# Kernel optimization log

Hardware: AMD Instinct MI355X
Metric: run time of the kernel (lower is better)

The kernel has to match this reference:

```python
"""Hybrid streaming-encoder block (one trunk layer).

Hymba-style meta tokens are prepended, then each layer applies a pre-RMSNorm
parallel token-mixing sub-layer with two branches computed from one combined input
projection:
  A) differential attention (Diff-Transformer) with ALiBi and the block-causal chunk mask,
  B) forgetting attention (FoX) with per-head data-dependent forget gates and a per-frame causal mask.
Each branch is projected to D_MODEL, and the two are merged by per-channel sigmoid gates
computed from the normalised input (Griffin-style). One output projection and a residual add
follow. Next comes a pre-RMSNorm SwiGLU FFN with a residual add, then a final RMSNorm.
Meta tokens are dropped at the end.

Input  x: (BATCH, SEQ, D_MODEL) float32
Output  : (BATCH, SEQ, D_MODEL)
"""
import math
import jax, jax.numpy as jnp
from jax import lax
import numpy as np

D_MODEL = 2048
BATCH = 4
SEQ = 8192
DEPTH = 1

CHUNK = 64
N_META = 16
Q_BLOCK = 128
N_DIFF_HEADS = 4
DIFF_HEAD_DIM = 128
DIFF_WIDTH = N_DIFF_HEADS * 2 * DIFF_HEAD_DIM
N_FOX_HEADS = 8
FOX_HEAD_DIM = 128
FOX_WIDTH = N_FOX_HEADS * FOX_HEAD_DIM
D_FF = -(-8 * D_MODEL // (3 * 256)) * 256
RMS_EPS = 1e-6
SUBLN_EPS = 1e-5
SPLIT_SIZES = [DIFF_WIDTH, DIFF_WIDTH, DIFF_WIDTH, FOX_WIDTH, FOX_WIDTH, FOX_WIDTH,
               N_FOX_HEADS, D_MODEL, D_MODEL]
SPLIT_OFFSETS = np.cumsum(SPLIT_SIZES)[:-1].tolist()
N_IN_COLS = int(sum(SPLIT_SIZES))


def _rms_norm(x, g, eps):
    xf = x.astype(jnp.float32)
    y = xf * lax.rsqrt(jnp.mean(xf * xf, axis=-1, keepdims=True) + eps)
    return (y * g.astype(jnp.float32)).astype(x.dtype)


def _chunk_id(pos):
    return jnp.where(pos < N_META, 0, 1 + (pos - N_META) // CHUNK)


def _alibi_slopes(n):
    return jnp.asarray([2.0 ** (-8.0 * (i + 1) / n) for i in range(n)], dtype=jnp.float32)


def _diff_attention(q, k, v, lam, slopes, pos):
    b, l = q.shape[0], q.shape[1]
    n_blk = l // Q_BLOCK
    key_chunk = _chunk_id(pos)
    q_blk = jnp.moveaxis(q.reshape(b, n_blk, Q_BLOCK, N_DIFF_HEADS, 2, DIFF_HEAD_DIM), 1, 0)
    pos_blk = pos.reshape(n_blk, Q_BLOCK)
    scale = DIFF_HEAD_DIM ** -0.5

    def one_block(args):
        qi, pi = args
        s = jnp.einsum("bqhcd,bkhcd->bhcqk", qi, k).astype(jnp.float32) * scale
        dist = jnp.abs(pi[:, None] - pos[None, :]).astype(jnp.float32)
        s = s - slopes[:, None, None, None] * dist
        visible = key_chunk[None, :] <= _chunk_id(pi)[:, None]
        p = jax.nn.softmax(jnp.where(visible, s, -jnp.inf), axis=-1)
        w = p[:, :, 0] - lam * p[:, :, 1]
        return jnp.einsum("bhqk,bkhe->bqhe", w.astype(v.dtype), v)

    o = lax.map(one_block, (q_blk, pos_blk))
    return jnp.moveaxis(o, 0, 1).reshape(b, l, N_DIFF_HEADS, 2 * DIFF_HEAD_DIM)


def _forgetting_attention(q, k, v, log_f, pos):
    b, l = q.shape[0], q.shape[1]
    n_blk = l // Q_BLOCK
    cum = jnp.moveaxis(jnp.cumsum(log_f, axis=1), 2, 1)
    q_blk = jnp.moveaxis(q.reshape(b, n_blk, Q_BLOCK, N_FOX_HEADS, FOX_HEAD_DIM), 1, 0)
    c_blk = jnp.moveaxis(cum.reshape(b, N_FOX_HEADS, n_blk, Q_BLOCK), 2, 0)
    pos_blk = pos.reshape(n_blk, Q_BLOCK)
    scale = FOX_HEAD_DIM ** -0.5

    def one_block(args):
        qi, ci, pi = args
        s = (jnp.einsum("bqhd,bkhd->bhqk", qi, k).astype(jnp.float32) * scale
             + (ci[:, :, :, None] - cum[:, :, None, :]))
        visible = pos[None, :] <= pi[:, None]
        p = jax.nn.softmax(jnp.where(visible, s, -jnp.inf), axis=-1)
        return jnp.einsum("bhqk,bkhd->bqhd", p.astype(v.dtype), v)

    o = lax.map(one_block, (q_blk, c_blk, pos_blk))
    return jnp.moveaxis(o, 0, 1).reshape(b, l, N_FOX_HEADS * FOX_HEAD_DIM)


def _hybrid_layer(h, pos, slopes, lambda_init, g_mix, w_in, lambda_q1, lambda_k1, lambda_q2,
                  lambda_k2, g_subln, b_f, w_branch_a, w_branch_f, w_out, g_ffn, w_gate,
                  w_up, w_down):
    b, l, _ = h.shape
    u = _rms_norm(h, g_mix, RMS_EPS)
    z = u @ w_in
    qa, ka, va, qf, kf, vf, zf, za_gate, zf_gate = jnp.split(z, SPLIT_OFFSETS, axis=-1)

    lam = (jnp.exp(jnp.sum(lambda_q1.astype(jnp.float32) * lambda_k1.astype(jnp.float32)))
           - jnp.exp(jnp.sum(lambda_q2.astype(jnp.float32) * lambda_k2.astype(jnp.float32)))
           + lambda_init)
    oa = _diff_attention(qa.reshape(b, l, N_DIFF_HEADS, 2, DIFF_HEAD_DIM),
                         ka.reshape(b, l, N_DIFF_HEADS, 2, DIFF_HEAD_DIM),
                         va.reshape(b, l, N_DIFF_HEADS, 2 * DIFF_HEAD_DIM),
                         lam, slopes, pos)
    oa = (_rms_norm(oa, g_subln, SUBLN_EPS) * (1.0 - lambda_init)).reshape(b, l, DIFF_WIDTH)

    log_f = jax.nn.log_sigmoid(zf.astype(jnp.float32) + b_f.astype(jnp.float32))
    of = _forgetting_attention(qf.reshape(b, l, N_FOX_HEADS, FOX_HEAD_DIM),
                               kf.reshape(b, l, N_FOX_HEADS, FOX_HEAD_DIM),
                               vf.reshape(b, l, N_FOX_HEADS, FOX_HEAD_DIM),
                               log_f, pos)

    merged = jax.nn.sigmoid(za_gate) * (oa @ w_branch_a) + jax.nn.sigmoid(zf_gate) * (of @ w_branch_f)
    h = h + merged @ w_out

    v2 = _rms_norm(h, g_ffn, RMS_EPS)
    h = h + (jax.nn.silu(v2 @ w_gate) * (v2 @ w_up)) @ w_down
    return h


def setup_inputs(seed: int = 0) -> dict:
    key = jax.random.key(seed)
    ks = jax.random.split(key, 20)
    f32 = jnp.float32

    def nrm(k, shape, scale):
        return jax.random.normal(k, shape, f32) * scale

    return {
        "x": nrm(ks[0], (BATCH, SEQ, D_MODEL), 1.0),
        "meta": nrm(ks[1], (N_META, D_MODEL), 1.0),
        "g_mix": 1.0 + nrm(ks[2], (DEPTH, D_MODEL), 0.02),
        "w_in": nrm(ks[3], (DEPTH, D_MODEL, N_IN_COLS), D_MODEL ** -0.5),
        "lambda_q1": nrm(ks[4], (DEPTH, DIFF_HEAD_DIM), 0.1),
        "lambda_k1": nrm(ks[5], (DEPTH, DIFF_HEAD_DIM), 0.1),
        "lambda_q2": nrm(ks[6], (DEPTH, DIFF_HEAD_DIM), 0.1),
        "lambda_k2": nrm(ks[7], (DEPTH, DIFF_HEAD_DIM), 0.1),
        "g_subln": 1.0 + nrm(ks[8], (DEPTH, 2 * DIFF_HEAD_DIM), 0.02),
        "b_f": jax.random.uniform(ks[9], (DEPTH, N_FOX_HEADS), f32, 1.0, 4.0),
        "w_branch_a": nrm(ks[10], (DEPTH, DIFF_WIDTH, D_MODEL), DIFF_WIDTH ** -0.5),
        "w_branch_f": nrm(ks[11], (DEPTH, FOX_WIDTH, D_MODEL), FOX_WIDTH ** -0.5),
        "w_out": nrm(ks[12], (DEPTH, D_MODEL, D_MODEL), D_MODEL ** -0.5),
        "g_ffn": 1.0 + nrm(ks[13], (DEPTH, D_MODEL), 0.02),
        "w_gate": nrm(ks[14], (DEPTH, D_MODEL, D_FF), D_MODEL ** -0.5),
        "w_up": nrm(ks[15], (DEPTH, D_MODEL, D_FF), D_MODEL ** -0.5),
        "w_down": nrm(ks[16], (DEPTH, D_FF, D_MODEL), D_FF ** -0.5),
        "g_final": 1.0 + nrm(ks[17], (D_MODEL,), 0.02),
    }


def reference(x, meta, g_mix, w_in, lambda_q1, lambda_k1, lambda_q2, lambda_k2, g_subln, b_f,
              w_branch_a, w_branch_f, w_out, g_ffn, w_gate, w_up, w_down, g_final):
    b, s, _ = x.shape
    l_real = s + N_META
    l_pad = -(-l_real // Q_BLOCK) * Q_BLOCK
    h = jnp.concatenate([jnp.broadcast_to(meta[None].astype(x.dtype), (b, N_META, D_MODEL)), x], axis=1)
    h = jnp.pad(h, ((0, 0), (0, l_pad - l_real), (0, 0)))
    pos = jnp.arange(l_pad, dtype=jnp.int32)
    slopes = _alibi_slopes(N_DIFF_HEADS)
    for i in range(DEPTH):
        lambda_init = 0.8 - 0.6 * math.exp(-0.3 * i)
        h = _hybrid_layer(h, pos, slopes, lambda_init, g_mix[i], w_in[i], lambda_q1[i],
                          lambda_k1[i], lambda_q2[i], lambda_k2[i], g_subln[i], b_f[i],
                          w_branch_a[i], w_branch_f[i], w_out[i], g_ffn[i], w_gate[i],
                          w_up[i], w_down[i])
    h = _rms_norm(h, g_final, RMS_EPS)
    return h[:, N_META:N_META + s]
```

## Files before the change

### kernel.hip

```cpp
#include <hip/hip_runtime.h>
#include <hip/hip_cooperative_groups.h>
#include <cstdio>
#include <cstdint>
namespace cg = cooperative_groups;

#ifndef REP_PHASE
#define REP_PHASE -1
#endif
#ifndef ONE_LAUNCH
#define ONE_LAUNCH 1
#endif

typedef unsigned short bf16_t;
typedef short bf16x8 __attribute__((ext_vector_type(8)));
typedef short s16x4 __attribute__((ext_vector_type(4)));
typedef float f32x4 __attribute__((ext_vector_type(4)));
typedef float f32x16 __attribute__((ext_vector_type(16)));
typedef unsigned u32x4 __attribute__((ext_vector_type(4)));
typedef unsigned u32x2 __attribute__((ext_vector_type(2)));

constexpr int DM = 2048, NBATCH = 4, SEQ = 8192, NMETA = 16;
constexpr int VPAD = 48;
constexpr int LB = 8256;
constexpr int M = NBATCH * SEQ;
constexpr int MQ = M + 64;
constexpr int NINC = 10248;
constexpr int N1 = 10240;
constexpr int DFF = 5632, N5 = 2 * DFF;
constexpr int NHD = 48;

constexpr size_t SZ_W1T = (size_t)N1 * DM * 2, SZ_WAT = (size_t)DM * 1024 * 2, SZ_WOT = (size_t)DM * DM * 2, SZ_W5T = (size_t)N5 * DM * 2, SZ_WDT = (size_t)DM * DFF * 2;
constexpr size_t WS_W1T = 0, WS_WAT = WS_W1T + SZ_W1T, WS_WFT = WS_WAT + SZ_WAT, WS_WOT = WS_WFT + SZ_WAT, WS_W5T = WS_WOT + SZ_WOT, WS_WDT = WS_W5T + SZ_W5T;
constexpr size_t WS_RA = WS_WDT + SZ_WDT;
constexpr size_t SZ_RA = (size_t)MQ * DM * 2;
constexpr size_t WS_RB = WS_RA + SZ_RA;
constexpr size_t SZ_RB = (size_t)NHD * MQ * 128 * 2;
constexpr size_t WS_RG = WS_RB + SZ_RB;
constexpr size_t SZ_RG = (size_t)M * 4096 * 2;
constexpr size_t WS_RSTD1 = WS_RG + SZ_RG, WS_SSQ2 = WS_RSTD1 + (size_t)MQ * 4, WS_SSQ3 = WS_SSQ2 + (size_t)M * 4;
constexpr size_t WS_LOGF = WS_SSQ3 + (size_t)M * 4, WS_CUM = WS_LOGF + (size_t)32 * LB * 4;
constexpr size_t WS_SCR = WS_CUM + (size_t)32 * LB * 4;
constexpr size_t WS_KSQ = WS_SCR + (size_t)256 * 262144;
constexpr size_t WS_QCTR = WS_KSQ + (size_t)16 * MQ * 4;
constexpr size_t WS_END = WS_QCTR + 256;
constexpr int LDS_BYTES = 131072;

namespace pg8 {
#define PG8_LAS __attribute__((address_space(3)))
constexpr int BM = 256, BK = 64, HALF = 128, HTB = HALF * BK * 2, STAGE_BYTES = 8 * HTB, NXCD = 8, WGM = 8;
__host__ __device__ __forceinline__ int lds_byte(int r, int c) { const int st = (r >> 4) * 2 + (c >> 5), rr = r & 15, cc = c & 31, ob = rr * 64 + cc * 2; return st * 1024 + (ob ^ (((ob >> 9) & 1) << 5)); }
__host__ __device__ __forceinline__ void stage_rc(int b, int& R, int& C) { const int st = b / 1024, sb = b % 1024, swz = sb ^ (((sb >> 9) & 1) << 5); R = (st >> 1) * 16 + swz / 64; C = (st & 1) * 32 + (swz % 64) / 2; }
__host__ __device__ __forceinline__ int perm32(int rho) { const int n = rho >> 4, i = rho & 15; return 8 * (i >> 2) + 4 * n + (i & 3); }
struct Unit { int pm, pn; };
struct Gemm { const bf16_t* A; const bf16_t* Bt; int M, N, K; };
struct StaticOrder {
    int nM, nN, nwg, G, c;
    __host__ __device__ void init(int M_, int N_, int G_, int c_) { nM = M_ / BM; nN = N_ / BM; nwg = nM * nN; G = G_; c = c_; }
    __host__ __device__ bool next(int i, Unit& u) const {
        const long L = (long)i * G + c; if (L >= nwg) return false;
        int wgid = (int)L; { const int q = nwg / NXCD, r = nwg % NXCD, xcd = wgid % NXCD, off = wgid / NXCD; wgid = (xcd < r ? xcd * (q + 1) : r * (q + 1) + (xcd - r) * q) + off; }
        const int nig = WGM * nN, gid = wgid / nig, fm = gid * WGM, gsz = (nM - fm) < WGM ? (nM - fm) : WGM;
        u.pm = fm + ((wgid % nig) % gsz); u.pn = (wgid % nig) / gsz; return true;
    }
    __device__ __forceinline__ void a_ready(const Unit&) const {}
    __device__ __forceinline__ void done(const Unit&) const {}
};
__device__ __forceinline__ unsigned cvt_pk_bf16(float lo, float hi) { unsigned r; asm volatile("v_cvt_pk_bf16_f32 %0, %1, %2" : "=v"(r) : "v"(lo), "v"(hi)); return r; }

template <class Epi, class Sched>
__device__ __forceinline__ void gemm_phase(PG8_LAS unsigned char* lds, const Gemm g, const Sched& S, const Epi& E, const int tid) {
    const int wid = __builtin_amdgcn_readfirstlane(tid >> 6), lane = tid & 63, wr = wid >> 2, wc = wid & 3, fr = lane & 15, fq = lane >> 4;
    const int K = g.K, nt = K / BK;
    unsigned voffA[2], voffB[2];
#pragma unroll
    for (int i = 0; i < 2; ++i) { int R, C; stage_rc(tid * 16 + i * 8192, R, C); const int Rb = Epi::PERM ? ((R & ~31) + perm32(R & 31)) : R;
        voffA[i] = (unsigned)(R * K + C) * 2u; voffB[i] = (unsigned)(Rb * K + C) * 2u; }
    const size_t kstep = (size_t)(BK * 2);
    const size_t hstep = (size_t)HALF * K * 2;
    const size_t tstep = 2 * hstep;
    const unsigned ldsw = (unsigned)wid * 1024u;
    const int aoff = lds_byte(wr * 64 + fr, fq * 8), boff = lds_byte(wc * 32 + fr, fq * 8);
#define PG8_SA(b, h) (((b) * 2 + (h)) * HTB)
#define PG8_SB(b, h) ((4 + (b) * 2 + (h)) * HTB)
#define PG8_STAGE(bufoff, gbase, voff) do { _Pragma("unroll") for (int _i = 0; _i < 2; ++_i) \
        __builtin_amdgcn_global_load_lds((const unsigned*)((const char*)(gbase) + (voff)[_i]), (PG8_LAS unsigned*)(lds + (bufoff) + ldsw + _i * 8192), 16, 0, 0); } while (0)
#define PG8_LDA(dst, b, h) do { _Pragma("unroll") for (int m = 0; m < 4; ++m) _Pragma("unroll") for (int k = 0; k < 2; ++k) dst[m][k] = *(const PG8_LAS bf16x8*)(lds + PG8_SA(b, h) + aoff + m * 2048 + k * 1024); } while (0)
#define PG8_LDB(dst, b, h) do { _Pragma("unroll") for (int n = 0; n < 2; ++n) _Pragma("unroll") for (int k = 0; k < 2; ++k) dst[n][k] = *(const PG8_LAS bf16x8*)(lds + PG8_SB(b, h) + boff + n * 2048 + k * 1024); } while (0)
#define PG8_MMA(ai, bj, At, Bt) do { __builtin_amdgcn_s_setprio(1); _Pragma("unroll") for (int m = 0; m < 4; ++m) _Pragma("unroll") for (int n = 0; n < 2; ++n) _Pragma("unroll") for (int k = 0; k < 2; ++k) \
        acc[ai][bj][m][n] = __builtin_amdgcn_mfma_f32_16x16x32_bf16(Bt[n][k], At[m][k], acc[ai][bj][m][n], 0, 0, 0); __builtin_amdgcn_s_setprio(0); } while (0)
#define PG8_WAIT_V(n) asm volatile("s_waitcnt vmcnt(" #n ")" ::: "memory")
#define PG8_WAIT_L(n) asm volatile("s_waitcnt lgkmcnt(" #n ")" ::: "memory")
#define PG8_BAR __builtin_amdgcn_s_barrier()
#define PG8_SCHED __builtin_amdgcn_sched_barrier(0)
    Unit cur, nxt; int ui = 0;
    if (!S.next(0, cur)) return;
    f32x4 acc[2][2][4][2];
#pragma unroll
    for (int a = 0; a < 2; ++a)
#pragma unroll
        for (int b = 0; b < 2; ++b)
#pragma unroll
            for (int m = 0; m < 4; ++m)
#pragma unroll
                for (int n = 0; n < 2; ++n) acc[a][b][m][n] = (f32x4){0.f, 0.f, 0.f, 0.f};
    bf16x8 At[4][2], B0[2][2], B1[2][2];
    const char* cA = (const char*)g.A + (size_t)cur.pm * tstep; const char* cB = (const char*)g.Bt + (size_t)cur.pn * tstep;
    S.a_ready(cur);
    PG8_STAGE(PG8_SB(0, 0), cB, voffB); PG8_STAGE(PG8_SA(0, 0), cA, voffA); PG8_STAGE(PG8_SB(0, 1), cB + hstep, voffB); PG8_STAGE(PG8_SA(0, 1), cA + hstep, voffA);
    if (wr == 1) PG8_BAR;
    PG8_WAIT_V(4); PG8_BAR;
    PG8_STAGE(PG8_SB(1, 0), cB + kstep, voffB); PG8_STAGE(PG8_SA(1, 0), cA + kstep, voffA); PG8_STAGE(PG8_SB(1, 1), cB + hstep + kstep, voffB);
    PG8_WAIT_V(6); PG8_BAR;
    for (;;) {
        const bool has_next = S.next(ui + 1, nxt);
        const char* nA = has_next ? (const char*)g.A + (size_t)nxt.pm * tstep : cA; const char* nB = has_next ? (const char*)g.Bt + (size_t)nxt.pn * tstep : cB;
        for (int t = 0; t < nt; t += 2) {
            const bool last = (t == nt - 2);
            const char* a1 = cA + (size_t)(t + 1) * kstep;
            const char* a2 = last ? nA : cA + (size_t)(t + 2) * kstep; const char* b2 = last ? nB : cB + (size_t)(t + 2) * kstep;
            const char* a3 = a2 + kstep; const char* b3 = b2 + kstep;
            if (last && has_next) S.a_ready(nxt);
            PG8_LDB(B0, 0, 0); PG8_SCHED; PG8_LDA(At, 0, 0); PG8_STAGE(PG8_SA(1, 1), a1 + hstep, voffA);
            PG8_WAIT_L(8); PG8_BAR; PG8_WAIT_L(0); PG8_MMA(0, 0, At, B0); PG8_BAR; PG8_SCHED;
            PG8_LDB(B1, 0, 1); PG8_STAGE(PG8_SB(0, 0), b2, voffB);
            PG8_BAR; PG8_WAIT_L(0); PG8_MMA(0, 1, At, B1); PG8_BAR;
            PG8_LDA(At, 0, 1); PG8_STAGE(PG8_SA(0, 0), a2, voffA);
            PG8_BAR; PG8_WAIT_L(0); PG8_MMA(1, 0, At, B0); PG8_BAR; PG8_SCHED;
            PG8_STAGE(PG8_SB(0, 1), b2 + hstep, voffB);
            PG8_WAIT_V(6); PG8_BAR; PG8_MMA(1, 1, At, B1); PG8_BAR;
            PG8_LDB(B0, 1, 0); PG8_SCHED; PG8_LDA(At, 1, 0); PG8_STAGE(PG8_SA(0, 1), a2 + hstep, voffA);
            PG8_WAIT_L(8); PG8_BAR; PG8_WAIT_L(0); PG8_MMA(0, 0, At, B0); PG8_BAR; PG8_SCHED;
            PG8_LDB(B1, 1, 1); PG8_STAGE(PG8_SB(1, 0), b3, voffB);
            PG8_BAR; PG8_WAIT_L(0); PG8_MMA(0, 1, At, B1); PG8_BAR;
            PG8_LDA(At, 1, 1); PG8_STAGE(PG8_SA(1, 0), a3, voffA);
            PG8_BAR; PG8_WAIT_L(0); PG8_MMA(1, 0, At, B0); PG8_BAR; PG8_SCHED;
            PG8_STAGE(PG8_SB(1, 1), b3 + hstep, voffB);
            PG8_WAIT_V(6); PG8_BAR; PG8_MMA(1, 1, At, B1); PG8_BAR;
        }
        E(acc, cur, wr, wc, fr, fq); S.done(cur);
        if (!has_next) break;
#pragma unroll
        for (int a = 0; a < 2; ++a)
#pragma unroll
            for (int b = 0; b < 2; ++b)
#pragma unroll
                for (int m = 0; m < 4; ++m)
#pragma unroll
                    for (int n = 0; n < 2; ++n) acc[a][b][m][n] = (f32x4){0.f, 0.f, 0.f, 0.f};
        cur = nxt; cA = nA; cB = nB; ++ui;
    }
    PG8_WAIT_V(0);
    if (wr == 0) PG8_BAR;
    PG8_BAR;
#undef PG8_SA
#undef PG8_SB
#undef PG8_STAGE
#undef PG8_LDA
#undef PG8_LDB
#undef PG8_MMA
#undef PG8_WAIT_V
#undef PG8_WAIT_L
#undef PG8_BAR
#undef PG8_SCHED
}
}

__device__ __forceinline__ int fresh_lane() { int l; asm volatile("v_mbcnt_lo_u32_b32 %0, -1, 0\n\tv_mbcnt_hi_u32_b32 %0, -1, %0" : "=v"(l)); return l; }
__device__ __forceinline__ float bf2f(unsigned short b) { return __uint_as_float(((unsigned)b) << 16); }
__device__ __forceinline__ float sigmoidf_(float x) { return __builtin_amdgcn_rcpf(1.0f + __builtin_amdgcn_exp2f(-1.4426950408889634f * x)); }
__device__ __forceinline__ u32x4 pack8u(f32x4 a, f32x4 b) { u32x4 w = {pg8::cvt_pk_bf16(a[0], a[1]), pg8::cvt_pk_bf16(a[2], a[3]), pg8::cvt_pk_bf16(b[0], b[1]), pg8::cvt_pk_bf16(b[2], b[3])}; return w; }
__device__ __forceinline__ void unpack8(u32x4 w, f32x4& a, f32x4& b) {
    a = (f32x4){__uint_as_float(w.x << 16), __uint_as_float(w.x & 0xffff0000u), __uint_as_float(w.y << 16), __uint_as_float(w.y & 0xffff0000u)};
    b = (f32x4){__uint_as_float(w.z << 16), __uint_as_float(w.z & 0xffff0000u), __uint_as_float(w.w << 16), __uint_as_float(w.w & 0xffff0000u)};
}
__device__ __forceinline__ float wave_sum(float v) {
#pragma unroll
    for (int o = 32; o >= 1; o >>= 1) v += __shfl_xor(v, o);
    return v;
}

typedef f32x4 Acc[2][2][4][2];
struct Epi1 { static constexpr bool PERM = true;
    bf16_t* QKV; bf16_t* GATES; const float* rstd; float* KSQ;
    __device__ __forceinline__ void operator()(const Acc& acc, const pg8::Unit& u, int wr, int wc, int fr, int fq) const {
        const int row0 = u.pm * 256 + wr * 64 + fr;
        if (u.pn < 24) {
            const bool iskh = (u.pn >= 4 && u.pn < 8) || (u.pn >= 16 && u.pn < 20);
            const int ks0 = u.pn < 8 ? 2 * u.pn - 8 : 2 * u.pn - 32 + 8;
#pragma unroll
            for (int ai = 0; ai < 2; ++ai)
#pragma unroll
                for (int m = 0; m < 4; ++m) { const int row = row0 + ai * 128 + m * 16; const float rs = rstd[row];
#pragma unroll
                    for (int bj = 0; bj < 2; ++bj) { bf16_t* dst = QKV + ((size_t)(2 * u.pn + bj) * MQ + row) * 128 + wc * 32 + 8 * fq;
                        const f32x4 v0 = acc[ai][bj][m][0] * rs, v1 = acc[ai][bj][m][1] * rs;
                        *(u32x4*)dst = pack8u(v0, v1);
                        if (iskh) { float ss = (v0[0] * v0[0] + v0[1] * v0[1]) + (v0[2] * v0[2] + v0[3] * v0[3]) + (v1[0] * v1[0] + v1[1] * v1[1]) + (v1[2] * v1[2] + v1[3] * v1[3]);
                            ss += __shfl_xor(ss, 16); ss += __shfl_xor(ss, 32);
                            if (fq == 0) unsafeAtomicAdd(KSQ + (size_t)(ks0 + bj) * MQ + row, ss); } } }
        } else {
            const int colb = (u.pn - 24) * 256 + wc * 32 + 8 * fq;
#pragma unroll
            for (int ai = 0; ai < 2; ++ai)
#pragma unroll
                for (int m = 0; m < 4; ++m) { const int row = row0 + ai * 128 + m * 16; const float rs = rstd[row];
#pragma unroll
                    for (int bj = 0; bj < 2; ++bj) { f32x4 v0 = acc[ai][bj][m][0] * rs, v1 = acc[ai][bj][m][1] * rs;
#pragma unroll
                        for (int j = 0; j < 4; ++j) { v0[j] = sigmoidf_(v0[j]); v1[j] = sigmoidf_(v1[j]); }
                        *(u32x4*)(GATES + (size_t)row * 4096 + colb + bj * 128) = pack8u(v0, v1); } }
        }
    }
};
struct Epi3a { static constexpr bool PERM = true;
    float* TMP; const bf16_t* GATES;
    __device__ __forceinline__ void operator()(const Acc& acc, const pg8::Unit& u, int wr, int wc, int fr, int fq) const {
        const int row0 = u.pm * 256 + wr * 64 + fr, col0 = u.pn * 256 + wc * 32 + 8 * fq;
#pragma unroll
        for (int ai = 0; ai < 2; ++ai)
#pragma unroll
            for (int m = 0; m < 4; ++m) { const int row = row0 + ai * 128 + m * 16;
#pragma unroll
                for (int bj = 0; bj < 2; ++bj) { const int col = col0 + bj * 128; f32x4 g0, g1; unpack8(*(const u32x4*)(GATES + (size_t)row * 4096 + col), g0, g1);
                    float* d = TMP + (size_t)row * DM + col; *(f32x4*)d = acc[ai][bj][m][0] * g0; *(f32x4*)(d + 4) = acc[ai][bj][m][1] * g1; } }
    }
};
struct Epi3b { static constexpr bool PERM = true;
    const float* TMP; const bf16_t* GATES; bf16_t* MERGED;
    __device__ __forceinline__ void operator()(const Acc& acc, const pg8::Unit& u, int wr, int wc, int fr, int fq) const {
        const int row0 = u.pm * 256 + wr * 64 + fr, col0 = u.pn * 256 + wc * 32 + 8 * fq;
#pragma unroll
        for (int ai = 0; ai < 2; ++ai)
#pragma unroll
            for (int m = 0; m < 4; ++m) { const int row = row0 + ai * 128 + m * 16;
#pragma unroll
                for (int bj = 0; bj < 2; ++bj) { const int col = col0 + bj * 128; f32x4 g0, g1; unpack8(*(const u32x4*)(GATES + (size_t)row * 4096 + 2048 + col), g0, g1);
                    const float* s = TMP + (size_t)row * DM + col; const f32x4 t0 = *(const f32x4*)s, t1 = *(const f32x4*)(s + 4);
                    *(u32x4*)(MERGED + (size_t)row * DM + col) = pack8u(t0 + acc[ai][bj][m][0] * g0, t1 + acc[ai][bj][m][1] * g1); } }
    }
};
struct Epi4 { static constexpr bool PERM = true;
    const float* x; float* out; bf16_t* H1B; float* ssq;
    __device__ __forceinline__ void operator()(const Acc& acc, const pg8::Unit& u, int wr, int wc, int fr, int fq) const {
        const int row0 = u.pm * 256 + wr * 64 + fr, col0 = u.pn * 256 + wc * 32 + 8 * fq;
#pragma unroll
        for (int ai = 0; ai < 2; ++ai)
#pragma unroll
            for (int m = 0; m < 4; ++m) { const int row = row0 + ai * 128 + m * 16; const size_t orow = (size_t)row; float ss = 0.f;
#pragma unroll
                    for (int bj = 0; bj < 2; ++bj) { const int col = col0 + bj * 128; const float* xs = x + orow * DM + col;
                        const f32x4 h0 = *(const f32x4*)xs + acc[ai][bj][m][0], h1 = *(const f32x4*)(xs + 4) + acc[ai][bj][m][1];
                        float* d = out + orow * DM + col; *(f32x4*)d = h0; *(f32x4*)(d + 4) = h1;
                        *(u32x4*)(H1B + (size_t)row * DM + col) = pack8u(h0, h1);
                        ss += (h0[0] * h0[0] + h0[1] * h0[1]) + (h0[2] * h0[2] + h0[3] * h0[3]) + (h1[0] * h1[0] + h1[1] * h1[1]) + (h1[2] * h1[2] + h1[3] * h1[3]); }
                    ss += __shfl_xor(ss, 16); ss += __shfl_xor(ss, 32);
                    if (fq == 0) unsafeAtomicAdd(ssq + row, ss); }
    }
};
struct Epi5 { static constexpr bool PERM = true;
    const float* ssq; bf16_t* ACT;
    __device__ __forceinline__ void operator()(const Acc& acc, const pg8::Unit& u, int wr, int wc, int fr, int fq) const {
        const int row0 = u.pm * 256 + wr * 64 + fr, col0 = u.pn * 128 + wc * 32 + 8 * fq;
#pragma unroll
        for (int ai = 0; ai < 2; ++ai)
#pragma unroll
            for (int m = 0; m < 4; ++m) { const int row = row0 + ai * 128 + m * 16; const float rs = __builtin_amdgcn_rsqf(ssq[row] * (1.0f / 2048.0f) + 1e-6f);
                f32x4 o[2];
#pragma unroll
                for (int n = 0; n < 2; ++n) { const f32x4 g = acc[ai][0][m][n] * rs, up = acc[ai][1][m][n] * rs;
#pragma unroll
                    for (int j = 0; j < 4; ++j) o[n][j] = g[j] * sigmoidf_(g[j]) * up[j]; }
                *(u32x4*)(ACT + (size_t)row * DFF + col0) = pack8u(o[0], o[1]); }
    }
};
struct Epi6 { static constexpr bool PERM = true;
    float* out; float* ssq;
    __device__ __forceinline__ void operator()(const Acc& acc, const pg8::Unit& u, int wr, int wc, int fr, int fq) const {
        const int row0 = u.pm * 256 + wr * 64 + fr, col0 = u.pn * 256 + wc * 32 + 8 * fq;
#pragma unroll
        for (int ai = 0; ai < 2; ++ai)
#pragma unroll
            for (int m = 0; m < 4; ++m) { const int row = row0 + ai * 128 + m * 16; const size_t orow = (size_t)row; float ss = 0.f;
#pragma unroll
                    for (int bj = 0; bj < 2; ++bj) { const int col = col0 + bj * 128; float* d = out + orow * DM + col;
                        const f32x4 h0 = *(const f32x4*)d + acc[ai][bj][m][0], h1 = *(const f32x4*)(d + 4) + acc[ai][bj][m][1];
                        *(f32x4*)d = h0; *(f32x4*)(d + 4) = h1;
                        ss += (h0[0] * h0[0] + h0[1] * h0[1]) + (h0[2] * h0[2] + h0[3] * h0[3]) + (h1[0] * h1[0] + h1[1] * h1[1]) + (h1[2] * h1[2] + h1[3] * h1[3]); }
                    ss += __shfl_xor(ss, 16); ss += __shfl_xor(ss, 32);
                    if (fq == 0) unsafeAtomicAdd(ssq + row, ss); }
    }
};

namespace att {
constexpr int D = 128, NW = 8, QBLK = 32, KVBLK = 64, QB = 256;
constexpr int SHM_V = KVBLK * D * 2, SHM_K = KVBLK * D * 2;
constexpr int LDS_WS = 2 * SHM_V + 2 * SHM_K;
constexpr int LDS_TAB = LDS_WS + NW * 64 * 4;
constexpr float SCALE = 0.08838834764831845f;
constexpr float THR = 8.f;
#define KSWZ(row, colB) ((row) * 256 + ((colB) ^ (((row) & 7) << 4)))
#define SBAR() __builtin_amdgcn_sched_barrier(0)
__device__ __forceinline__ int v_st(int k, int c) { const int kk = (k & ~0xC) | ((k & 4) << 1) | ((k & 8) >> 1); return ((kk >> 3) * 4 + (c >> 5)) * 512 + ((kk & 7) * 32 + (c & 31)) * 2; }
__device__ __forceinline__ int v_rd_base(int lane) { return ((lane & 3) << 3) | (((lane >> 2) & 3) << 6) | (((lane >> 4) & 1) << 5) | (((lane >> 5) & 1) << 8); }
constexpr int v_rd_off(int d0, int ks, int half) { return d0 * 512 + ks * 4096 + half * 2048; }
__device__ __forceinline__ int crow(int r, int hi) { return (r & 3) + 8 * (r >> 2) + 4 * hi; }
__device__ __forceinline__ unsigned cvtpk(float lo, float hi) { unsigned r; asm volatile("v_cvt_pk_bf16_f32 %0, %1, %2" : "=v"(r) : "v"(lo), "v"(hi)); return r; }
__device__ __forceinline__ bf16x8 load8(const bf16_t* p) { return *reinterpret_cast<const bf16x8*>(p); }
__device__ __forceinline__ void mask_tile(f32x16& p0, f32x16& p1, int dqe, int dqt, unsigned W, float s2) {
    const float NEG = -__builtin_inff();
#pragma unroll
    for (int r = 0; r < 16; ++r) {
        const int c = (r & 3) + 8 * (r >> 2);
        const int a0 = c - dqt, a1 = c + 32 - dqt;
        p0[r] -= s2 * (float)(a0 > 0 ? a0 : 0);
        p1[r] -= s2 * (float)(a1 > 0 ? a1 : 0);
        if ((unsigned)(dqe - c) >= W) p0[r] = NEG;
        if ((unsigned)(dqe - c - 32) >= W) p1[r] = NEG;
    }
}
__device__ __forceinline__ void partialSM(f32x16& p0, f32x16& p1, float& m_reg, float& mn, float& alpha, bool& skip) {
    float pmax = p0[0]; for (int r = 1; r < 16; ++r) pmax = fmaxf(pmax, p0[r]); for (int r = 0; r < 16; ++r) pmax = fmaxf(pmax, p1[r]);
    { auto rr = __builtin_amdgcn_permlane32_swap(__float_as_uint(pmax), __float_as_uint(pmax), false, false);
      pmax = fmaxf(__uint_as_float(rr[0]), __uint_as_float(rr[1])); }
    constexpr float C2 = 1.4426950408889634f * SCALE;
    skip = __all((pmax - m_reg) * C2 < -150.f);
    if (skip) { mn = m_reg; alpha = 1.f; return; }
    if (__builtin_expect(__all((pmax - m_reg) * SCALE <= THR), 1)) { mn = m_reg; alpha = 1.f; }
    else { mn = fmaxf(m_reg, pmax); alpha = __builtin_amdgcn_exp2f((m_reg - mn) * C2); m_reg = mn; }
    const float mnL = -mn * C2;
    for (int r = 0; r < 16; ++r) p0[r] = fmaf(p0[r], C2, mnL); for (int r = 0; r < 16; ++r) p1[r] = fmaf(p1[r], C2, mnL);
    for (int r = 0; r < 16; ++r) p0[r] = __builtin_amdgcn_exp2f(p0[r]);
}
__device__ __forceinline__ void finishSM(f32x16& p0, f32x16& p1, float alpha, float& l_reg, bf16x8& pa0, bf16x8& pa1, bf16x8& pa2, bf16x8& pa3) {
    for (int r = 0; r < 16; ++r) p1[r] = __builtin_amdgcn_exp2f(p1[r]);
    float ps = 0; for (int r = 0; r < 16; ++r) ps += p0[r]; for (int r = 0; r < 16; ++r) ps += p1[r];
    { auto rr = __builtin_amdgcn_permlane32_swap(__float_as_uint(ps), __float_as_uint(ps), false, false);
      ps = __uint_as_float(rr[0]) + __uint_as_float(rr[1]); }
    l_reg = l_reg * alpha + ps;
#define PK4(P, B_, OUT) do { unsigned a0 = cvtpk(P[B_+0], P[B_+1]), a1 = cvtpk(P[B_+2], P[B_+3]);                          \
        unsigned b0 = cvtpk(P[B_+4], P[B_+5]), b1 = cvtpk(P[B_+6], P[B_+7]);                                             \
        auto r0 = __builtin_amdgcn_permlane32_swap(a0, b0, false, false); auto r1 = __builtin_amdgcn_permlane32_swap(a1, b1, false, false); \
        u32x4 w = {r0[0], r1[0], r0[1], r1[1]}; OUT = *reinterpret_cast<bf16x8*>(&w); } while (0)
    PK4(p0, 0, pa0); PK4(p0, 8, pa1); PK4(p1, 0, pa2); PK4(p1, 8, pa3);
#undef PK4
}
template <int KB>
__device__ __forceinline__ void qkt(f32x16& p0, f32x16& p1, const char* K_lds, int r32, int hi, const bf16x8* qr) {
    p0 = f32x16{}; p1 = f32x16{};
    const char* kb[4];
#pragma unroll
    for (int dd = 0; dd < 4; ++dd) kb[dd] = K_lds + KB * SHM_K + KSWZ(r32, (dd * 16 + hi * 8) * 2);
#pragma unroll
    for (int d0 = 0; d0 < 8; ++d0) { const char* a = kb[d0 & 3] + (d0 >> 2) * 128;
        bf16x8 b0 = *reinterpret_cast<const bf16x8*>(a);
        bf16x8 b1 = *reinterpret_cast<const bf16x8*>(a + 32 * 256);
        p0 = __builtin_amdgcn_mfma_f32_32x32x16_bf16(b0, qr[d0], p0, 0, 0, 0);
        p1 = __builtin_amdgcn_mfma_f32_32x32x16_bf16(b1, qr[d0], p1, 0, 0, 0); }
}
template <int VB>
__device__ __forceinline__ void pv_tile(f32x16* o, int vb0, bf16x8 pa0, bf16x8 pa1, bf16x8 pa2, bf16x8 pa3) {
#define TRRD(dst, off) asm volatile("ds_read_b64_tr_b16 %0, %1 offset:%2" : "=&v"(dst) : "v"(vb0), "i"(off) : "memory")
#define PV_D0(d0) do { s16x4 l0, l1, l2, l3, h0, h1, h2, h3; constexpr int b_ = VB * SHM_V + v_rd_off(d0, 0, 0); \
        TRRD(l0, b_); TRRD(h0, b_ + 2048); TRRD(l1, b_ + 4096); TRRD(h1, b_ + 6144); TRRD(l2, b_ + 8192); TRRD(h2, b_ + 10240); TRRD(l3, b_ + 12288); TRRD(h3, b_ + 14336); \
        asm volatile("s_waitcnt lgkmcnt(0)" ::: "memory"); SBAR();   \
        o[d0] = __builtin_amdgcn_mfma_f32_32x32x16_bf16(pa0, (bf16x8){l0[0], l0[1], l0[2], l0[3], h0[0], h0[1], h0[2], h0[3]}, o[d0], 0, 0, 0);   \
        o[d0] = __builtin_amdgcn_mfma_f32_32x32x16_bf16(pa1, (bf16x8){l1[0], l1[1], l1[2], l1[3], h1[0], h1[1], h1[2], h1[3]}, o[d0], 0, 0, 0);   \
        o[d0] = __builtin_amdgcn_mfma_f32_32x32x16_bf16(pa2, (bf16x8){l2[0], l2[1], l2[2], l2[3], h2[0], h2[1], h2[2], h2[3]}, o[d0], 0, 0, 0);   \
        o[d0] = __builtin_amdgcn_mfma_f32_32x32x16_bf16(pa3, (bf16x8){l3[0], l3[1], l3[2], l3[3], h3[0], h3[1], h3[2], h3[3]}, o[d0], 0, 0, 0); } while (0)
    PV_D0(0); PV_D0(1); PV_D0(2); PV_D0(3);
#undef PV_D0
#undef TRRD
}
struct Blk { const bf16_t* Q; const bf16_t* K; const bf16_t* V; const bf16_t* K0; const bf16_t* V0; bf16_t* O; int P0; int mode; float s2; };
struct Seam { bf16x8 qr[8]; bf16x8 st_v0, st_v1, st_k0, st_k1; };
#define ROW(p, k0, rr) ((p) + (size_t)((k0) + (rr)) * D + sc)
#define VMW() asm volatile("s_waitcnt vmcnt(0)" ::: "memory")
#define VMWN(n) asm volatile("s_waitcnt vmcnt(%0)" :: "i"(n) : "memory")
#define SLOAD_H(Kp, Vp, k0) do { S.st_v0 = load8(ROW(Vp, k0, sr)); S.st_v1 = load8(ROW(Vp, k0, 32 + sr));              \
                         S.st_k0 = load8(ROW(Kp, k0, sr)); S.st_k1 = load8(ROW(Kp, k0, 32 + sr)); } while (0)
#define SWRITE_HK(bf) do { *(bf16x8*)(K_lds + (bf) * SHM_K + kws) = S.st_k0; *(bf16x8*)(K_lds + (bf) * SHM_K + kws + 32 * 256) = S.st_k1; } while (0)
#define SWRITE_HV(bf) do { *(bf16x8*)(V_lds + (bf) * SHM_V + vst0) = S.st_v0; *(bf16x8*)(V_lds + (bf) * SHM_V + vst1) = S.st_v1; } while (0)
#define SWRITE_H(bf) do { SWRITE_HV(bf); SWRITE_HK(bf); } while (0)
__device__ __forceinline__ void attn_prime(const Blk& cur, char* lds, Seam& S, const int tid) {
    const int wid = __builtin_amdgcn_readfirstlane(tid >> 6), lane = tid & 63, r32 = lane & 31, hi = lane >> 5;
    for (int d0 = 0; d0 < 8; ++d0) S.qr[d0] = load8(cur.Q + (size_t)(wid * QBLK + r32) * D + d0 * 16 + hi * 8);
}
__device__ __forceinline__ void attn_block(const Blk& cur, const bf16_t* nxtQ, char* lds, Seam& S, float lam, float* scrT, float* scrD, const float* g_subln, const int tid, const int j_lo) {
    const int wid = __builtin_amdgcn_readfirstlane(tid >> 6), lane = tid & 63, r32 = lane & 31, hi = lane >> 5;
    const int NT = (cur.P0 + QB - 1) / KVBLK + 1 - j_lo;
    const int qlo = cur.P0 + wid * QBLK;
    const int qt4 = qlo + r32 - 4 * hi;
    const bool isdiff = cur.mode != 0;
    char* V_lds = lds; char* K_lds = lds + 2 * SHM_V;
    float* ws = (float*)(lds + LDS_WS) + wid * 64; float* li_l = ws, * al_l = ws + 32;
    float m_reg = ((const float*)(lds + LDS_TAB))[qlo + r32] - 226.27417f, l_reg = 0; f32x16 o[4] = {};
    const int sr = tid >> 4, sc = (tid & 15) * 8, vst0 = v_st(sr, sc), vst1 = v_st(32 + sr, sc), kws = KSWZ(sr, sc * 2);
    const int vb0 = (int)(uintptr_t)V_lds + v_rd_base(lane);
    const bf16_t* Kh = cur.K; const bf16_t* Vh = cur.V;
#define RESC(a) do { if (__any((a) < 1.f)) { if (hi == 0) al_l[r32] = (a); asm volatile("s_waitcnt lgkmcnt(0)" ::: "memory");              \
                     for (int d_ = 0; d_ < 4; ++d_) for (int r = 0; r < 16; ++r) o[d_][r] *= al_l[crow(r, hi)]; } } while (0)
#define KBASE(t) ((j_lo + (t)) * KVBLK)
#define BIAS(P0_, P1_, t) do { int h_ = hi; asm volatile("" : "+v"(h_)); const float* tb_ = (const float*)(lds + LDS_TAB) + (4 * h_ + KBASE(t));         \
        _Pragma("unroll") for (int i_ = 0; i_ < 4; ++i_) { const f32x4 b0_ = *(const f32x4*)(tb_ + 8 * i_), b1_ = *(const f32x4*)(tb_ + 32 + 8 * i_); \
            _Pragma("unroll") for (int j_ = 0; j_ < 4; ++j_) { P0_[4 * i_ + j_] += b0_[j_]; P1_[4 * i_ + j_] += b1_[j_]; } } } while (0)
#define MASKT(P0_, P1_, t) do { const int kb_ = KBASE(t); BIAS(P0_, P1_, t); if (kb_ + KVBLK - 1 > qlo || kb_ == 0) { int q_ = qt4; asm volatile("" : "+v"(q_)); const int qt_ = q_ + 4 * hi, qe_ = isdiff ? (qt_ | 63) : qt_;      \
            mask_tile(P0_, P1_, qe_ - kb_ - 4 * hi, q_ - kb_, (unsigned)(qe_ - 47), cur.s2); } } while (0)
#define SEAM_K0() do { VMWN(8); SWRITE_HK(0); SBAR(); } while (0)
    f32x16 pA0, pA1, pB0, pB1; float mnA, mnB, alA, alB; bf16x8 pa0, pa1, pa2, pa3; bool skA, skB;
    { const bf16_t* kp = j_lo == 0 ? cur.K0 : Kh + (size_t)j_lo * KVBLK * D; const bf16_t* vp = j_lo == 0 ? cur.V0 : Vh + (size_t)j_lo * KVBLK * D;
      SLOAD_H(kp, vp, 0); VMW(); SWRITE_H(0); SBAR(); }
    if (NT > 1) { SLOAD_H(Kh, Vh, KBASE(1)); }
    __syncthreads();
    SBAR(); qkt<0>(pA0, pA1, K_lds, r32, hi, S.qr);
    MASKT(pA0, pA1, 0); partialSM(pA0, pA1, m_reg, mnA, alA, skA);
    if (NT > 1) { VMW(); SWRITE_H(1); }
    __syncthreads();
#define HALF_STEP(PX0, PX1, mnX, alX, skX, PY0, PY1, alY, skY, t, KB, VB, SB_) do {                                                      \
        SBAR(); qkt<KB>(PX0, PX1, K_lds, r32, hi, S.qr);                                             \
        if (!(skY)) finishSM(PY0, PY1, alY, l_reg, pa0, pa1, pa2, pa3); SBAR();                                               \
        if ((t) + 1 < NT) { SLOAD_H(Kh, Vh, KBASE((t) + 1)); SBAR(); }                                               \
        if (!(skY)) pv_tile<VB>(o, vb0, pa0, pa1, pa2, pa3); MASKT(PX0, PX1, (t)); partialSM(PX0, PX1, m_reg, mnX, alX, skX);                                        \
        __syncthreads();                                                                                                      \
        if ((t) + 1 < NT) { VMW(); SWRITE_H(SB_); }                                                                          \
        RESC(alX); __syncthreads(); } while (0)
    for (int t = 1; t + 1 < NT; t += 2) {
        HALF_STEP(pB0, pB1, mnB, alB, skB, pA0, pA1, alA, skA, t, 1, 0, 0);
        HALF_STEP(pA0, pA1, mnA, alA, skA, pB0, pB1, alB, skB, t + 1, 0, 1, 1);
    }
    const bool even = (NT & 1) == 0;
    if (even) { SBAR(); qkt<1>(pB0, pB1, K_lds, r32, hi, S.qr); SBAR(); }
    { int t2 = tid; asm volatile("" : "+v"(t2));
      const int l2 = t2 & 63;
      const unsigned qoff = (unsigned)((wid * QBLK + (l2 & 31)) * D + (l2 >> 5) * 8);
#pragma unroll
      for (int d0 = 0; d0 < 8; ++d0) S.qr[d0] = load8(nxtQ + qoff + d0 * 16); }
    SBAR();
    if (!skA) finishSM(pA0, pA1, alA, l_reg, pa0, pa1, pa2, pa3); SBAR();
    if (!skA) pv_tile<0>(o, vb0, pa0, pa1, pa2, pa3);
    if (even) { MASKT(pB0, pB1, NT - 1); partialSM(pB0, pB1, m_reg, mnB, alB, skB); __syncthreads(); RESC(alB);
        if (!skB) { finishSM(pB0, pB1, alB, l_reg, pa0, pa1, pa2, pa3); SBAR(); pv_tile<1>(o, vb0, pa0, pa1, pa2, pa3); } }
    SBAR();
    int ln = lane; asm volatile("" : "+v"(ln));
    const int r32e = ln & 31;
    if (hi == 0) li_l[r32] = l_reg; asm volatile("s_waitcnt lgkmcnt(0)" ::: "memory");
    float rli[16];
#pragma unroll
    for (int r = 0; r < 16; ++r) rli[r] = __builtin_amdgcn_rcpf(li_l[crow(r, hi)]);
    const int mode = cur.mode;
    if (mode == 0) {
        bf16_t* Ow = cur.O + (size_t)(wid * QBLK) * 1024;
#pragma unroll
        for (int r = 0; r < 16; ++r) { const int orow = crow(r, hi);
#pragma unroll
            for (int d0 = 0; d0 < 4; ++d0) { const float v = o[d0][r] * rli[r]; const float vn = __shfl_xor(v, 1);
                if ((r32e & 1) == 0) *(unsigned*)(Ow + (orow * 1024 + d0 * 32 + r32e)) = cvtpk(v, vn); } }
    } else if (mode == 1) {
        float* T = scrT + (wid * 4096 + ln);
#pragma unroll
        for (int r = 0; r < 16; ++r)
#pragma unroll
            for (int d0 = 0; d0 < 4; ++d0) T[(r * 4 + d0) * 64] = o[d0][r] * rli[r];
    } else {
        const float* T = scrT + (wid * 4096 + ln); float* Dl = scrD + (wid * 4096 + ln);
#pragma unroll
        for (int r = 0; r < 16; ++r)
#pragma unroll
            for (int d0 = 0; d0 < 4; ++d0) o[d0][r] = __hip_atomic_load(T + (r * 4 + d0) * 64, __ATOMIC_RELAXED, __HIP_MEMORY_SCOPE_AGENT) - lam * (o[d0][r] * rli[r]);
        if (mode == 2) {
#pragma unroll
            for (int r = 0; r < 16; ++r)
#pragma unroll
                for (int d0 = 0; d0 < 4; ++d0) Dl[(r * 4 + d0) * 64] = o[d0][r];
        } else {
            bf16_t* Ow = cur.O + (size_t)(wid * QBLK) * 1024;
            float gs0[4], gs1[4];
#pragma unroll
            for (int d0 = 0; d0 < 4; ++d0) { gs0[d0] = g_subln[d0 * 32 + r32e] * 0.8f; gs1[d0] = g_subln[128 + d0 * 32 + r32e] * 0.8f; }
#pragma unroll
            for (int r = 0; r < 16; ++r) { const int orow = crow(r, hi);
                float e0[4]; float ss = 0.f;
#pragma unroll
                for (int d0 = 0; d0 < 4; ++d0) { e0[d0] = __hip_atomic_load(Dl + (r * 4 + d0) * 64, __ATOMIC_RELAXED, __HIP_MEMORY_SCOPE_AGENT); ss += e0[d0] * e0[d0] + o[d0][r] * o[d0][r]; }
                ss += __shfl_xor(ss, 1); ss += __shfl_xor(ss, 2); ss += __shfl_xor(ss, 4); ss += __shfl_xor(ss, 8); ss += __shfl_xor(ss, 16);
                const float rn = __builtin_amdgcn_rsqf(ss * (1.0f / 256.0f) + 1e-5f);
#pragma unroll
                for (int d0 = 0; d0 < 4; ++d0) { const float v0 = e0[d0] * rn * gs0[d0], v1 = o[d0][r] * rn * gs1[d0]; const float v0n = __shfl_xor(v0, 1), v1n = __shfl_xor(v1, 1);
                    if ((r32e & 1) == 0) { *(unsigned*)(Ow + (orow * 1024 + d0 * 32 + r32e)) = cvtpk(v0, v0n); *(unsigned*)(Ow + (orow * 1024 + 128 + d0 * 32 + r32e)) = cvtpk(v1, v1n); } }
                asm volatile("" ::: "memory"); }
        }
    }
    __syncthreads();
#undef RESC
#undef KBASE
#undef BIAS
#undef MASKT
#undef SEAM_K0
#undef HALF_STEP
}
#undef ROW
#undef VMW
#undef VMWN
#undef SLOAD_H
#undef SWRITE_HK
#undef SWRITE_HV
#undef SWRITE_H
}

struct Params { const float* in[18]; float* out; unsigned char* ws; int ph_lo, ph_hi; };

__device__ __forceinline__ void transpose_job(const float* __restrict__ src, int ld, int col0, int nN, int Kdim, bf16_t* __restrict__ dst, int up, const float* __restrict__ scale, float* tile, const int tid) {
    const int nK = Kdim / 64, total = nK * nN;
    f32x4 v[2];
    int t = blockIdx.x;
    if (t < total) { const int k0 = (t / nN) * 64, n0 = (t % nN) * 64;
#pragma unroll
        for (int i = 0; i < 2; ++i) { const int idx = tid + 512 * i, kk = idx >> 4, c4 = idx & 15; v[i] = *(const f32x4*)(src + (size_t)(k0 + kk) * ld + col0 + n0 + c4 * 4) * (scale ? scale[k0 + kk] : 1.0f); } }
    for (; t < total; t += gridDim.x) {
        const int k0 = (t / nN) * 64, n0 = (t % nN) * 64;
#pragma unroll
        for (int i = 0; i < 2; ++i) { const int idx = tid + 512 * i, kk = idx >> 4, c4 = idx & 15;
#pragma unroll
            for (int j = 0; j < 4; ++j) tile[kk * 65 + c4 * 4 + j] = v[i][j]; }
        const int tn = t + gridDim.x;
        if (tn < total) { const int k1 = (tn / nN) * 64, n1 = (tn % nN) * 64;
#pragma unroll
            for (int i = 0; i < 2; ++i) { const int idx = tid + 512 * i, kk = idx >> 4, c4 = idx & 15; v[i] = *(const f32x4*)(src + (size_t)(k1 + kk) * ld + col0 + n1 + c4 * 4) * (scale ? scale[k1 + kk] : 1.0f); } }
        __syncthreads();
        { const int n = tid >> 3, kc = (tid & 7) * 8; f32x4 a, b;
#pragma unroll
            for (int j = 0; j < 4; ++j) { a[j] = tile[(kc + j) * 65 + n]; b[j] = tile[(kc + 4 + j) * 65 + n]; }
            const int drow = (up < 0) ? (n0 + n) : (256 * (n0 >> 7) + (n0 & 127) + up * 128 + n);
            *(u32x4*)(dst + (size_t)drow * Kdim + k0 + kc) = pack8u(a, b); }
        __syncthreads();
    }
}

__global__ void __launch_bounds__(512, 2) fwd_kernel(Params p) {
    extern __shared__ __attribute__((aligned(16))) unsigned char lds[];
    cg::grid_group grid = cg::this_grid();
    const int wid = __builtin_amdgcn_readfirstlane(threadIdx.x >> 6), G = gridDim.x, bx = blockIdx.x;
    unsigned char* ws = p.ws;
    bf16_t* W1T = (bf16_t*)(ws + WS_W1T); bf16_t* WAT = (bf16_t*)(ws + WS_WAT); bf16_t* WFT = (bf16_t*)(ws + WS_WFT); bf16_t* WOT = (bf16_t*)(ws + WS_WOT);
    bf16_t* W5T = (bf16_t*)(ws + WS_W5T); bf16_t* WDT = (bf16_t*)(ws + WS_WDT);
    bf16_t* XB = (bf16_t*)(ws + WS_RA); bf16_t* OA = (bf16_t*)(ws + WS_RA); bf16_t* OF = (bf16_t*)(ws + WS_RA + (size_t)M * 1024 * 2); bf16_t* H1B = (bf16_t*)(ws + WS_RA);
    bf16_t* QKV = (bf16_t*)(ws + WS_RB); float* TMP = (float*)(ws + WS_RB); bf16_t* MERGED = (bf16_t*)(ws + WS_RB + (size_t)M * DM * 4); bf16_t* ACT = (bf16_t*)(ws + WS_RB);
    bf16_t* GATES = (bf16_t*)(ws + WS_RG);
    float* RSTD1 = (float*)(ws + WS_RSTD1); float* SSQ2 = (float*)(ws + WS_SSQ2); float* SSQ3 = (float*)(ws + WS_SSQ3);
    float* LOGF = (float*)(ws + WS_LOGF); float* CUM = (float*)(ws + WS_CUM); float* KSQ = (float*)(ws + WS_KSQ);
    const int lo = p.ph_lo, hi_ = p.ph_hi;
#define IN(k) (lo <= (k) && (k) < hi_)
#define SEAM(k) do { if (IN(k) && IN((k) + 1)) grid.sync(); } while (0)

    for (int rep_ = 0; rep_ < (REP_PHASE == 0 ? 2 : 1); ++rep_) if (IN(0)) {
        if (rep_) grid.sync();
        const int lane = fresh_lane(), tid = wid * 64 + lane;
        float* tile = (float*)lds;
        const float* w_in = p.in[3];
        transpose_job(w_in, NINC, 0, 96, DM, W1T, -1, p.in[2], tile, tid);
        transpose_job(w_in, NINC, 6152, 64, DM, W1T + (size_t)6144 * DM, -1, p.in[2], tile, tid);
        transpose_job(p.in[10], DM, 0, 32, 1024, WAT, -1, nullptr, tile, tid);
        transpose_job(p.in[11], DM, 0, 32, 1024, WFT, -1, nullptr, tile, tid);
        transpose_job(p.in[12], DM, 0, 32, DM, WOT, -1, nullptr, tile, tid);
        transpose_job(p.in[14], DFF, 0, 88, DM, W5T, 0, p.in[13], tile, tid);
        transpose_job(p.in[15], DFF, 0, 88, DM, W5T, 1, p.in[13], tile, tid);
        transpose_job(p.in[16], DM, 0, 32, DFF, WDT, -1, nullptr, tile, tid);
        float* WF = (float*)lds;
        for (int k = tid; k < DM; k += 512) { const float g = p.in[2][k]; const f32x4 a = *(const f32x4*)(w_in + (size_t)k * NINC + 6144), b = *(const f32x4*)(w_in + (size_t)k * NINC + 6148);
#pragma unroll
            for (int j = 0; j < 4; ++j) { WF[j * DM + k] = a[j] * g; WF[(4 + j) * DM + k] = b[j] * g; } }
        __syncthreads();
        const float* x = p.in[0]; const float* meta = p.in[1]; const float* b_f = p.in[9];
        for (int job = bx * 8 + wid; job < M + NMETA; job += G * 8) {
            const bool ismeta = job >= M; const int row = ismeta ? job + VPAD : job;
            const float* src = ismeta ? meta + (size_t)(job - M) * DM : x + (size_t)job * DM;
            f32x4 v[8]; float ss = 0.f; float zf[8];
#pragma unroll
            for (int j = 0; j < 8; ++j) zf[j] = 0.f;
#pragma unroll
            for (int i = 0; i < 8; ++i) { v[i] = *(const f32x4*)(src + i * 256 + lane * 4);
                ss += (v[i][0] * v[i][0] + v[i][1] * v[i][1]) + (v[i][2] * v[i][2] + v[i][3] * v[i][3]); }
#pragma unroll
            for (int i = 0; i < 8; ++i) {
                u32x2 w; w.x = pg8::cvt_pk_bf16(v[i][0], v[i][1]); w.y = pg8::cvt_pk_bf16(v[i][2], v[i][3]);
                *(u32x2*)(XB + (size_t)row * DM + i * 256 + lane * 4) = w;
#pragma unroll
                for (int j = 0; j < 8; ++j) { const f32x4 wv = *(const f32x4*)(WF + j * DM + i * 256 + lane * 4); zf[j] += (v[i][0] * wv[0] + v[i][1] * wv[1]) + (v[i][2] * wv[2] + v[i][3] * wv[3]); } }
            ss = wave_sum(ss);
#pragma unroll
            for (int j = 0; j < 8; ++j) zf[j] = wave_sum(zf[j]);
            const float rs = __builtin_amdgcn_rsqf(ss * (1.0f / 2048.0f) + 1e-6f);
            if (lane == 0) { RSTD1[row] = rs; if (!ismeta) { SSQ2[row] = 0.f; SSQ3[row] = 0.f; } }
            if (lane < 8) { float zz = zf[0];
#pragma unroll
                for (int j = 1; j < 8; ++j) zz = (lane == j) ? zf[j] : zz;
                const float y = zz * rs + b_f[lane];
                const float lf = fminf(y, 0.f) - log1pf(__expf(-fabsf(y)));
                if (!ismeta) { const int b = job >> 13, t = job & (SEQ - 1); LOGF[(size_t)(b * 8 + lane) * LB + 64 + t] = lf; }
                else { const int vp = VPAD + (job - M);
#pragma unroll
                    for (int b = 0; b < NBATCH; ++b) LOGF[(size_t)(b * 8 + lane) * LB + vp] = lf; } }
        }
        for (int i = bx * 512 + tid; i < 16 * MQ; i += G * 512) KSQ[i] = 0.f;
        if (bx == 0 && tid == 0) *(unsigned*)(ws + WS_QCTR) = 0u;
        if (bx == 0) for (int i = tid; i < 32 * VPAD; i += 512) LOGF[(size_t)(i / VPAD) * LB + (i % VPAD)] = 0.f;
        __syncthreads();
    }
    SEAM(0);

    for (int rep_ = 0; rep_ < (REP_PHASE == 1 ? 2 : 1); ++rep_) if (IN(1)) {
        if (rep_) grid.sync();
        const int lane = fresh_lane(), tid = wid * 64 + lane;
        if (bx < 32) {
            const float* srcp = LOGF + (size_t)bx * LB; float* dstp = CUM + (size_t)bx * LB; float* red = (float*)lds;
            const int i0 = tid * 17; float vals[17]; float s = 0.f;
#pragma unroll
            for (int i = 0; i < 17; ++i) { const int k = i0 + i; vals[i] = k < LB ? srcp[k] : 0.f; s += vals[i]; vals[i] = s; }
            float incl = s;
#pragma unroll
            for (int o = 1; o < 64; o <<= 1) { const float t = __shfl_up(incl, o); if (lane >= o) incl += t; }
            if (lane == 63) red[wid] = incl;
            __syncthreads();
            float base = incl - s;
            for (int w = 0; w < wid; ++w) base += red[w];
#pragma unroll
            for (int i = 0; i < 17; ++i) { const int k = i0 + i; if (k < LB) dstp[k] = (base + vals[i]) * 11.313708498984761f; }
            __syncthreads();
        }
        {
            bf16_t* xm = (bf16_t*)lds;
            for (int i = tid; i < 16 * 256; i += 512) *(u32x4*)(xm + (size_t)i * 8) = *(const u32x4*)(XB + (size_t)(M + VPAD) * DM + (size_t)i * 8);
            { const int i = bx * 512 + tid; if (i < 32 * VPAD * 16) { const int sl = i / (VPAD * 16), r = (i / 16) % VPAD, ch = i % 16; const int hd = sl < 16 ? 8 + sl : 16 + sl;
                *(u32x4*)(QKV + ((size_t)hd * MQ + M + r) * 128 + ch * 8) = (u32x4){0u, 0u, 0u, 0u}; } }
            __syncthreads();
            for (int c0 = bx * 16; c0 < 4096; c0 += G * 16) {
#pragma unroll 1
                for (int cc = 0; cc < 2; ++cc) { const int c = c0 + wid * 2 + cc, sl = c >> 7, hd = sl < 16 ? 8 + sl : 16 + sl, n = hd * 128 + (c & 127);
                    f32x4 wa[8];
#pragma unroll
                    for (int q = 0; q < 4; ++q) unpack8(*(const u32x4*)(W1T + (size_t)n * DM + lane * 32 + q * 8), wa[2 * q], wa[2 * q + 1]);
                    float mine = 0.f;
#pragma unroll 1
                    for (int j = 0; j < 16; ++j) { float a = 0.f;
#pragma unroll
                        for (int q = 0; q < 4; ++q) { f32x4 x0, x1; unpack8(*(const u32x4*)(xm + (size_t)j * DM + lane * 32 + q * 8), x0, x1);
                            a += (x0[0] * wa[2 * q][0] + x0[1] * wa[2 * q][1]) + (x0[2] * wa[2 * q][2] + x0[3] * wa[2 * q][3]) + (x1[0] * wa[2 * q + 1][0] + x1[1] * wa[2 * q + 1][1]) + (x1[2] * wa[2 * q + 1][2] + x1[3] * wa[2 * q + 1][3]); }
                        a = wave_sum(a); mine = (lane == j) ? a : mine; }
                    if (lane < 16) { const float v = mine * RSTD1[M + VPAD + lane]; QKV[((size_t)hd * MQ + M + VPAD + lane) * 128 + (c & 127)] = (bf16_t)(pg8::cvt_pk_bf16(v, v) & 0xffffu);
                        if (sl < 8 || (sl >= 16 && sl < 24)) unsafeAtomicAdd(KSQ + (size_t)(sl < 8 ? sl : sl - 8) * MQ + M + VPAD + lane, v * v); } }
            }
            __syncthreads();
        }
        pg8::Gemm g{XB, W1T, M, N1, DM}; pg8::StaticOrder S; S.init(M, N1, G, bx);
        Epi1 E{QKV, GATES, RSTD1, KSQ};
        pg8::gemm_phase<Epi1, pg8::StaticOrder>((PG8_LAS unsigned char*)lds, g, S, E, wid * 64 + fresh_lane());
    }
    SEAM(1);

    for (int rep_ = 0; rep_ < (REP_PHASE == 2 ? 2 : 1); ++rep_) if (IN(2)) {
        if (rep_) grid.sync();
        const int lane = fresh_lane(), tid = wid * 64 + lane;
        float lam;
        { const float* q1 = p.in[4]; const float* k1 = p.in[5]; const float* q2 = p.in[6]; const float* k2 = p.in[7];
          float s1 = q1[lane] * k1[lane] + q1[lane + 64] * k1[lane + 64], s2 = q2[lane] * k2[lane] + q2[lane + 64] * k2[lane + 64];
          s1 = wave_sum(s1); s2 = wave_sum(s2); lam = __expf(s1) - __expf(s2) + 0.2f; lam = __uint_as_float(__builtin_amdgcn_readfirstlane(__float_as_uint(lam))); }
        const float* g_subln = p.in[8];
        float* scrT = (float*)(ws + WS_SCR + (size_t)bx * 262144); float* scrD = scrT + 32768;
        float* tabw = (float*)(lds + att::LDS_TAB);
        constexpr int NITEM = 1536;
        unsigned* qctr = (unsigned*)(ws + WS_QCTR);
        float* red = (float*)(lds + att::LDS_TAB + 8256 * 4);
        auto grab = [&]() -> int { if (wid == 0 && fresh_lane() == 0) red[16] = __uint_as_float(atomicAdd(qctr, 1u)); __syncthreads();
                                   const int v = __builtin_amdgcn_readfirstlane((int)__float_as_uint(red[16])); __syncthreads(); return v; };
        auto desc = [&](int item, int ps) -> att::Blk {
            att::Blk r;
            if (item >= 512) { const int j = item - 512, h = j >> 7, b = (j >> 5) & 3, qb = 31 - (j & 31);
                const size_t rb = (size_t)b * SEQ + 256 * qb; r.P0 = 64 + 256 * qb; r.mode = 0; r.s2 = 0.f;
                r.Q = QKV + ((size_t)(24 + h) * MQ + rb) * 128; r.K = QKV + ((size_t)(32 + h) * MQ + (size_t)b * SEQ) * 128 - 64 * 128; r.V = QKV + ((size_t)(40 + h) * MQ + (size_t)b * SEQ) * 128 - 64 * 128;
                r.K0 = QKV + ((size_t)(32 + h) * MQ + M) * 128; r.V0 = QKV + ((size_t)(40 + h) * MQ + M) * 128;
                r.O = OF + rb * 1024 + h * 128; }
            else { const int h = 3 - (item >> 7), b = (item >> 5) & 3, qb = 31 - (item & 31), e = ps >> 1, c = ps & 1;
                const size_t rb = (size_t)b * SEQ + 256 * qb; r.P0 = 64 + 256 * qb; r.mode = (c == 0) ? 1 : (e == 0 ? 2 : 3);
                r.s2 = 2.0f * 11.313708498984761f * (h == 0 ? 0.25f : h == 1 ? 0.0625f : h == 2 ? 0.015625f : 0.00390625f);
                r.Q = QKV + ((size_t)(2 * h + c) * MQ + rb) * 128; r.K = QKV + ((size_t)(8 + 2 * h + c) * MQ + (size_t)b * SEQ) * 128 - 64 * 128; r.V = QKV + ((size_t)(16 + 2 * h + e) * MQ + (size_t)b * SEQ) * 128 - 64 * 128;
                r.K0 = QKV + ((size_t)(8 + 2 * h + c) * MQ + M) * 128; r.V0 = QKV + ((size_t)(16 + 2 * h + e) * MQ + M) * 128;
                r.O = OA + rb * 1024 + h * 256; }
            return r; };
        int item = grab();
        if (item < NITEM) {
            att::Seam S;
            { const att::Blk first = desc(item, 0); att::attn_prime(first, (char*)lds, S, wid * 64 + fresh_lane()); }
            while (item < NITEM) {
              const int item_next = grab();
              const int np = item < 512 ? 4 : 1;
              for (int ps = 0; ps < np; ++ps) {
                const att::Blk cur = desc(item, ps);
                const bf16_t* nxtQ = (ps + 1 < np) ? desc(item, ps + 1).Q : (item_next < NITEM ? desc(item_next, 0).Q : cur.Q);
                const int tt = wid * 64 + fresh_lane(), ln_ = tt & 63;
                float km = 0.f;
                { const int nk = cur.P0 + 256;
                  if (item >= 512) { const int j = item - 512, h = j >> 7, b = (j >> 5) & 3; const float* cm = CUM + (size_t)(b * 8 + h) * LB; const float cref = cm[cur.P0];
                      const float* kq = KSQ + (size_t)(8 + h) * MQ;
                      for (int k = tt; k < nk; k += 512) { tabw[k] = cref - cm[k]; km = fmaxf(km, kq[k < 64 ? M + k : b * SEQ + k - 64]); } }
                  else { const int h = 3 - (item >> 7), b = (item >> 5) & 3, c = ps & 1; const float sl = 0.5f * cur.s2; const float* kq = KSQ + (size_t)(2 * h + c) * MQ;
                      for (int k = tt; k < nk; k += 512) { tabw[k] = sl * (float)(k - cur.P0); km = fmaxf(km, kq[k < 64 ? M + k : b * SEQ + k - 64]); } } }
                float qs = 0.f;
#pragma unroll
                for (int d0 = 0; d0 < 8; ++d0) { f32x4 a, b2; unpack8(*reinterpret_cast<const u32x4*>(&S.qr[d0]), a, b2); qs += (a[0] * a[0] + a[1] * a[1]) + (a[2] * a[2] + a[3] * a[3]) + (b2[0] * b2[0] + b2[1] * b2[1]) + (b2[2] * b2[2] + b2[3] * b2[3]); }
                qs += __shfl_xor(qs, 32);
#pragma unroll
                for (int o = 32; o >= 1; o >>= 1) { qs = fmaxf(qs, __shfl_xor(qs, o)); km = fmaxf(km, __shfl_xor(km, o)); }
                if (ln_ == 0) { red[wid] = qs; red[8 + wid] = km; }
                __syncthreads();
                int j_lo;
                { float q2 = red[0], k2 = red[8];
#pragma unroll
                  for (int w = 1; w < 8; ++w) { q2 = fmaxf(q2, red[w]); k2 = fmaxf(k2, red[8 + w]); }
                  const float Bnd = sqrtf(q2 * k2) * 1.05f + 1.0f; const float thr = -(1176.3f + 226.3f + Bnd);
                  int lo_ = 0, hi_2 = (cur.P0 + 255) / 64;
                  while (lo_ < hi_2) { const int mid = (lo_ + hi_2) >> 1; if (tabw[64 * mid + 63] < thr) lo_ = mid + 1; else hi_2 = mid; }
                  j_lo = __builtin_amdgcn_readfirstlane(lo_); }
                att::attn_block(cur, nxtQ, (char*)lds, S, lam, scrT, scrD, g_subln, wid * 64 + fresh_lane(), j_lo);
              }
              item = item_next;
            }
        }
        asm volatile("s_waitcnt vmcnt(0)" ::: "memory");
        __syncthreads();
    }
    SEAM(2);

    for (int rep_ = 0; rep_ < (REP_PHASE == 3 ? 2 : 1); ++rep_) if (IN(3)) {
        if (rep_) grid.sync();
        { pg8::Gemm g{OA, WAT, M, DM, 1024}; pg8::StaticOrder S; S.init(M, DM, G, bx); Epi3a E{TMP, GATES};
          pg8::gemm_phase<Epi3a, pg8::StaticOrder>((PG8_LAS unsigned char*)lds, g, S, E, wid * 64 + fresh_lane()); }
        { pg8::Gemm g{OF, WFT, M, DM, 1024}; pg8::StaticOrder S; S.init(M, DM, G, bx); Epi3b E{TMP, GATES, MERGED};
          pg8::gemm_phase<Epi3b, pg8::StaticOrder>((PG8_LAS unsigned char*)lds, g, S, E, wid * 64 + fresh_lane()); }
    }
    SEAM(3);

    if (IN(4)) {
        pg8::Gemm g{MERGED, WOT, M, DM, DM}; pg8::StaticOrder S; S.init(M, DM, G, bx); Epi4 E{p.in[0], p.out, H1B, SSQ2};
        pg8::gemm_phase<Epi4, pg8::StaticOrder>((PG8_LAS unsigned char*)lds, g, S, E, wid * 64 + fresh_lane());
    }
    SEAM(4);

    for (int rep_ = 0; rep_ < (REP_PHASE == 5 ? 2 : 1); ++rep_) if (IN(5)) {
        if (rep_) grid.sync();
        pg8::Gemm g{H1B, W5T, M, N5, DM}; pg8::StaticOrder S; S.init(M, N5, G, bx); Epi5 E{SSQ2, ACT};
        pg8::gemm_phase<Epi5, pg8::StaticOrder>((PG8_LAS unsigned char*)lds, g, S, E, wid * 64 + fresh_lane());
    }
    SEAM(5);

    if (IN(6)) {
        pg8::Gemm g{ACT, WDT, M, DM, DFF}; pg8::StaticOrder S; S.init(M, DM, G, bx); Epi6 E{p.out, SSQ3};
        pg8::gemm_phase<Epi6, pg8::StaticOrder>((PG8_LAS unsigned char*)lds, g, S, E, wid * 64 + fresh_lane());
    }
    SEAM(6);

    if (IN(7)) {
        const int lane = fresh_lane();
        const float* gfin = p.in[17];
        f32x4 gv[8];
#pragma unroll
        for (int i = 0; i < 8; ++i) gv[i] = *(const f32x4*)(gfin + i * 256 + lane * 4);
        for (int orow = bx * 8 + wid; orow < NBATCH * SEQ; orow += G * 8) {
            const int row = orow;
            const float rs = __builtin_amdgcn_rsqf(SSQ3[row] * (1.0f / 2048.0f) + 1e-6f);
            float* d = p.out + (size_t)orow * DM + lane * 4;
#pragma unroll
            for (int i = 0; i < 8; ++i) { const f32x4 v = *(const f32x4*)(d + i * 256); *(f32x4*)(d + i * 256) = v * rs * gv[i]; }
        }
    }
#undef IN
#undef SEAM
}

extern "C" void kernel_launch(void* const* d_in, const int* in_sizes, int n_in, void* d_out, int out_size, void* d_ws, size_t ws_size, hipStream_t stream) {
    static int grid = 0;
    if (grid == 0) {
        if (n_in != 18 || ws_size < WS_END) { fprintf(stderr, "kernel_launch: need 18 inputs and >= %zu bytes of workspace (got %d, %zu)\n", (size_t)WS_END, n_in, ws_size); grid = -1; return; }
        int dev = 0, cus = 0, per_cu = 0;
        (void)hipGetDevice(&dev);
        if (hipDeviceGetAttribute(&cus, hipDeviceAttributeMultiprocessorCount, dev) != hipSuccess || cus <= 0) cus = 256;
        if (hipFuncSetAttribute((const void*)fwd_kernel, hipFuncAttributeMaxDynamicSharedMemorySize, LDS_BYTES) != hipSuccess) { fprintf(stderr, "kernel_launch: hipFuncSetAttribute failed\n"); }
        if (hipOccupancyMaxActiveBlocksPerMultiprocessor(&per_cu, (const void*)fwd_kernel, 512, LDS_BYTES) != hipSuccess || per_cu < 1) { fprintf(stderr, "kernel_launch: occupancy query says %d\n", per_cu); per_cu = 1; }
        (void)hipGetLastError();
        grid = cus * 1;
        if (grid > 256) grid = 256;
    }
    if (grid < 0) return;
    Params p{};
    for (int i = 0; i < 18; ++i) p.in[i] = (const float*)d_in[i];
    p.out = (float*)d_out; p.ws = (unsigned char*)d_ws;
#if ONE_LAUNCH
    p.ph_lo = 0; p.ph_hi = 8;
    void* args[] = {&p};
    hipError_t e = hipLaunchCooperativeKernel((const void*)fwd_kernel, dim3(grid), dim3(512), args, LDS_BYTES, stream);
    if (e != hipSuccess) fprintf(stderr, "cooperative launch failed: %s (grid %d)\n", hipGetErrorString(e), grid);
#else
    for (int ph = 0; ph < 8; ++ph) { p.ph_lo = ph; p.ph_hi = ph + 1; hipLaunchKernelGGL(fwd_kernel, dim3(grid), dim3(512), LDS_BYTES, stream, p); }
#endif
}
```

Baseline: 6.288 ms.

## Split diff-attention into independent value halves with deferred SubLN normalization pass

The diff-attention work is repartitioned: each item now covers one value half (e) with only two passes (c=0,1) instead of four, so the scratch exchange between passes and the in-block SubLN are removed. The blocks write unnormalized outputs plus per-row partial sums of squares, and a new grid-wide pass after a grid.sync applies the SubLN scale. Row sum-of-squares accumulators for the FFN norms are split into per-column-tile slots with plain atomics to reduce contention, and meta-key norms are computed on the fly instead of through atomics. The risks are an extra grid sync, an extra read-modify-write over OA, and duplicated QK score computation across the two value halves.

Result: no change. 6.195 ms (-1.5%).

```diff
diff --git a/kernel.hip b/kernel.hip
--- a/kernel.hip
+++ b/kernel.hip
@@ -37,12 +37,13 @@
 constexpr size_t SZ_RB = (size_t)NHD * MQ * 128 * 2;
 constexpr size_t WS_RG = WS_RB + SZ_RB;
 constexpr size_t SZ_RG = (size_t)M * 4096 * 2;
-constexpr size_t WS_RSTD1 = WS_RG + SZ_RG, WS_SSQ2 = WS_RSTD1 + (size_t)MQ * 4, WS_SSQ3 = WS_SSQ2 + (size_t)M * 4;
-constexpr size_t WS_LOGF = WS_SSQ3 + (size_t)M * 4, WS_CUM = WS_LOGF + (size_t)32 * LB * 4;
+constexpr size_t WS_RSTD1 = WS_RG + SZ_RG, WS_SSQ2 = WS_RSTD1 + (size_t)MQ * 4, WS_SSQ3 = WS_SSQ2 + (size_t)M * 8 * 4;
+constexpr size_t WS_LOGF = WS_SSQ3 + (size_t)M * 8 * 4, WS_CUM = WS_LOGF + (size_t)32 * LB * 4;
 constexpr size_t WS_SCR = WS_CUM + (size_t)32 * LB * 4;
 constexpr size_t WS_KSQ = WS_SCR + (size_t)256 * 262144;
 constexpr size_t WS_QCTR = WS_KSQ + (size_t)16 * MQ * 4;
-constexpr size_t WS_END = WS_QCTR + 256;
+constexpr size_t WS_SSQA = WS_QCTR + 256;
+constexpr size_t WS_END = WS_SSQA + (size_t)M * 8 * 4;
 constexpr int LDS_BYTES = 131072;
 
 namespace pg8 {
@@ -197,7 +198,7 @@
                         *(u32x4*)dst = pack8u(v0, v1);
                         if (iskh) { float ss = (v0[0] * v0[0] + v0[1] * v0[1]) + (v0[2] * v0[2] + v0[3] * v0[3]) + (v1[0] * v1[0] + v1[1] * v1[1]) + (v1[2] * v1[2] + v1[3] * v1[3]);
                             ss += __shfl_xor(ss, 16); ss += __shfl_xor(ss, 32);
-                            if (fq == 0) unsafeAtomicAdd(KSQ + (size_t)(ks0 + bj) * MQ + row, ss); } } }
+                            if (fq == 0) atomicAdd(KSQ + (size_t)(ks0 + bj) * MQ + row, ss); } } }
         } else {
             const int colb = (u.pn - 24) * 256 + wc * 32 + 8 * fq;
 #pragma unroll
@@ -254,7 +255,7 @@
                         *(u32x4*)(H1B + (size_t)row * DM + col) = pack8u(h0, h1);
                         ss += (h0[0] * h0[0] + h0[1] * h0[1]) + (h0[2] * h0[2] + h0[3] * h0[3]) + (h1[0] * h1[0] + h1[1] * h1[1]) + (h1[2] * h1[2] + h1[3] * h1[3]); }
                     ss += __shfl_xor(ss, 16); ss += __shfl_xor(ss, 32);
-                    if (fq == 0) unsafeAtomicAdd(ssq + row, ss); }
+                    if (fq == 0) atomicAdd(ssq + (size_t)u.pn * M + row, ss); }
     }
 };
 struct Epi5 { static constexpr bool PERM = true;
@@ -264,7 +265,10 @@
 #pragma unroll
         for (int ai = 0; ai < 2; ++ai)
 #pragma unroll
-            for (int m = 0; m < 4; ++m) { const int row = row0 + ai * 128 + m * 16; const float rs = __builtin_amdgcn_rsqf(ssq[row] * (1.0f / 2048.0f) + 1e-6f);
+            for (int m = 0; m < 4; ++m) { const int row = row0 + ai * 128 + m * 16; float sq = 0.f;
+#pragma unroll
+                for (int t = 0; t < 8; ++t) sq += ssq[(size_t)t * M + row];
+                const float rs = __builtin_amdgcn_rsqf(sq * (1.0f / 2048.0f) + 1e-6f);
                 f32x4 o[2];
 #pragma unroll
                 for (int n = 0; n < 2; ++n) { const f32x4 g = acc[ai][0][m][n] * rs, up = acc[ai][1][m][n] * rs;
@@ -287,7 +291,7 @@
                         *(f32x4*)d = h0; *(f32x4*)(d + 4) = h1;
                         ss += (h0[0] * h0[0] + h0[1] * h0[1]) + (h0[2] * h0[2] + h0[3] * h0[3]) + (h1[0] * h1[0] + h1[1] * h1[1]) + (h1[2] * h1[2] + h1[3] * h1[3]); }
                     ss += __shfl_xor(ss, 16); ss += __shfl_xor(ss, 32);
-                    if (fq == 0) unsafeAtomicAdd(ssq + row, ss); }
+                    if (fq == 0) atomicAdd(ssq + (size_t)u.pn * M + row, ss); }
     }
 };
 
@@ -385,7 +389,7 @@
     const int wid = __builtin_amdgcn_readfirstlane(tid >> 6), lane = tid & 63, r32 = lane & 31, hi = lane >> 5;
     for (int d0 = 0; d0 < 8; ++d0) S.qr[d0] = load8(cur.Q + (size_t)(wid * QBLK + r32) * D + d0 * 16 + hi * 8);
 }
-__device__ __forceinline__ void attn_block(const Blk& cur, const bf16_t* nxtQ, char* lds, Seam& S, float lam, float* scrT, float* scrD, const float* g_subln, const int tid, const int j_lo) {
+__device__ __forceinline__ void attn_block(const Blk& cur, const bf16_t* nxtQ, char* lds, Seam& S, float lam, float* scrT, const bf16_t* OAb, float* SSQAb, const int tid, const int j_lo) {
     const int wid = __builtin_amdgcn_readfirstlane(tid >> 6), lane = tid & 63, r32 = lane & 31, hi = lane >> 5;
     const int NT = (cur.P0 + QB - 1) / KVBLK + 1 - j_lo;
     const int qlo = cur.P0 + wid * QBLK;
@@ -461,33 +465,16 @@
 #pragma unroll
             for (int d0 = 0; d0 < 4; ++d0) T[(r * 4 + d0) * 64] = o[d0][r] * rli[r];
     } else {
-        const float* T = scrT + (wid * 4096 + ln); float* Dl = scrD + (wid * 4096 + ln);
-#pragma unroll
-        for (int r = 0; r < 16; ++r)
-#pragma unroll
-            for (int d0 = 0; d0 < 4; ++d0) o[d0][r] = __hip_atomic_load(T + (r * 4 + d0) * 64, __ATOMIC_RELAXED, __HIP_MEMORY_SCOPE_AGENT) - lam * (o[d0][r] * rli[r]);
-        if (mode == 2) {
-#pragma unroll
-            for (int r = 0; r < 16; ++r)
-#pragma unroll
-                for (int d0 = 0; d0 < 4; ++d0) Dl[(r * 4 + d0) * 64] = o[d0][r];
-        } else {
-            bf16_t* Ow = cur.O + (size_t)(wid * QBLK) * 1024;
-            float gs0[4], gs1[4];
-#pragma unroll
-            for (int d0 = 0; d0 < 4; ++d0) { gs0[d0] = g_subln[d0 * 32 + r32e] * 0.8f; gs1[d0] = g_subln[128 + d0 * 32 + r32e] * 0.8f; }
-#pragma unroll
-            for (int r = 0; r < 16; ++r) { const int orow = crow(r, hi);
-                float e0[4]; float ss = 0.f;
-#pragma unroll
-                for (int d0 = 0; d0 < 4; ++d0) { e0[d0] = __hip_atomic_load(Dl + (r * 4 + d0) * 64, __ATOMIC_RELAXED, __HIP_MEMORY_SCOPE_AGENT); ss += e0[d0] * e0[d0] + o[d0][r] * o[d0][r]; }
-                ss += __shfl_xor(ss, 1); ss += __shfl_xor(ss, 2); ss += __shfl_xor(ss, 4); ss += __shfl_xor(ss, 8); ss += __shfl_xor(ss, 16);
-                const float rn = __builtin_amdgcn_rsqf(ss * (1.0f / 256.0f) + 1e-5f);
-#pragma unroll
-                for (int d0 = 0; d0 < 4; ++d0) { const float v0 = e0[d0] * rn * gs0[d0], v1 = o[d0][r] * rn * gs1[d0]; const float v0n = __shfl_xor(v0, 1), v1n = __shfl_xor(v1, 1);
-                    if ((r32e & 1) == 0) { *(unsigned*)(Ow + (orow * 1024 + d0 * 32 + r32e)) = cvtpk(v0, v0n); *(unsigned*)(Ow + (orow * 1024 + 128 + d0 * 32 + r32e)) = cvtpk(v1, v1n); } }
-                asm volatile("" ::: "memory"); }
-        }
+        const float* T = scrT + (wid * 4096 + ln);
+        bf16_t* Ow = cur.O + (size_t)(wid * QBLK) * 1024; const size_t oo = (size_t)(cur.O - OAb); float* SSw = SSQAb + (oo >> 10) * 8 + ((oo >> 7) & 7) + (wid * QBLK) * 8;
+#pragma unroll
+        for (int r = 0; r < 16; ++r) { const int orow = crow(r, hi); float ss = 0.f;
+#pragma unroll
+            for (int d0 = 0; d0 < 4; ++d0) { const float v = __hip_atomic_load(T + (r * 4 + d0) * 64, __ATOMIC_RELAXED, __HIP_MEMORY_SCOPE_AGENT) - lam * (o[d0][r] * rli[r]); ss += v * v;
+                const float vn = __shfl_xor(v, 1);
+                if ((r32e & 1) == 0) *(unsigned*)(Ow + (orow * 1024 + d0 * 32 + r32e)) = cvtpk(v, vn); }
+            ss += __shfl_xor(ss, 1); ss += __shfl_xor(ss, 2); ss += __shfl_xor(ss, 4); ss += __shfl_xor(ss, 8); ss += __shfl_xor(ss, 16);
+            if (r32e == 0) SSw[orow * 8] = ss; }
     }
     __syncthreads();
 #undef RESC
@@ -506,6 +493,12 @@
 #undef SWRITE_H
 }
 
+__device__ __forceinline__ float metak2(const bf16_t* K0, int k) {
+    if (k < VPAD) return 0.f;
+    float a = 0.f;
+    for (int q = 0; q < 16; ++q) { f32x4 x0, x1; unpack8(*(const u32x4*)(K0 + (size_t)k * 128 + q * 8), x0, x1); a += (x0[0] * x0[0] + x0[1] * x0[1]) + (x0[2] * x0[2] + x0[3] * x0[3]) + (x1[0] * x1[0] + x1[1] * x1[1]) + (x1[2] * x1[2] + x1[3] * x1[3]); }
+    return a;
+}
 struct Params { const float* in[18]; float* out; unsigned char* ws; int ph_lo, ph_hi; };
 
 __device__ __forceinline__ void transpose_job(const float* __restrict__ src, int ld, int col0, int nN, int Kdim, bf16_t* __restrict__ dst, int up, const float* __restrict__ scale, float* tile, const int tid) {
@@ -537,6 +530,7 @@
 
 __global__ void __launch_bounds__(512, 2) fwd_kernel(Params p) {
     extern __shared__ __attribute__((aligned(16))) unsigned char lds[];
+    __builtin_assume(__builtin_amdgcn_workitem_id_y() == 0); __builtin_assume(__builtin_amdgcn_workitem_id_z() == 0);
     cg::grid_group grid = cg::this_grid();
     const int wid = __builtin_amdgcn_readfirstlane(threadIdx.x >> 6), G = gridDim.x, bx = blockIdx.x;
     unsigned char* ws = p.ws;
@@ -546,7 +540,7 @@
     bf16_t* QKV = (bf16_t*)(ws + WS_RB); float* TMP = (float*)(ws + WS_RB); bf16_t* MERGED = (bf16_t*)(ws + WS_RB + (size_t)M * DM * 4); bf16_t* ACT = (bf16_t*)(ws + WS_RB);
     bf16_t* GATES = (bf16_t*)(ws + WS_RG);
     float* RSTD1 = (float*)(ws + WS_RSTD1); float* SSQ2 = (float*)(ws + WS_SSQ2); float* SSQ3 = (float*)(ws + WS_SSQ3);
-    float* LOGF = (float*)(ws + WS_LOGF); float* CUM = (float*)(ws + WS_CUM); float* KSQ = (float*)(ws + WS_KSQ);
+    float* LOGF = (float*)(ws + WS_LOGF); float* CUM = (float*)(ws + WS_CUM); float* KSQ = (float*)(ws + WS_KSQ); float* SSQA = (float*)(ws + WS_SSQA);
     const int lo = p.ph_lo, hi_ = p.ph_hi;
 #define IN(k) (lo <= (k) && (k) < hi_)
 #define SEAM(k) do { if (IN(k) && IN((k) + 1)) grid.sync(); } while (0)
@@ -589,7 +583,8 @@
 #pragma unroll
             for (int j = 0; j < 8; ++j) zf[j] = wave_sum(zf[j]);
             const float rs = __builtin_amdgcn_rsqf(ss * (1.0f / 2048.0f) + 1e-6f);
-            if (lane == 0) { RSTD1[row] = rs; if (!ismeta) { SSQ2[row] = 0.f; SSQ3[row] = 0.f; } }
+            if (lane == 0) RSTD1[row] = rs;
+            if (lane < 8 && !ismeta) { SSQ2[(size_t)lane * M + row] = 0.f; SSQ3[(size_t)lane * M + row] = 0.f; }
             if (lane < 8) { float zz = zf[0];
 #pragma unroll
                 for (int j = 1; j < 8; ++j) zz = (lane == j) ? zf[j] : zz;
@@ -645,8 +640,7 @@
                         for (int q = 0; q < 4; ++q) { f32x4 x0, x1; unpack8(*(const u32x4*)(xm + (size_t)j * DM + lane * 32 + q * 8), x0, x1);
                             a += (x0[0] * wa[2 * q][0] + x0[1] * wa[2 * q][1]) + (x0[2] * wa[2 * q][2] + x0[3] * wa[2 * q][3]) + (x1[0] * wa[2 * q + 1][0] + x1[1] * wa[2 * q + 1][1]) + (x1[2] * wa[2 * q + 1][2] + x1[3] * wa[2 * q + 1][3]); }
                         a = wave_sum(a); mine = (lane == j) ? a : mine; }
-                    if (lane < 16) { const float v = mine * RSTD1[M + VPAD + lane]; QKV[((size_t)hd * MQ + M + VPAD + lane) * 128 + (c & 127)] = (bf16_t)(pg8::cvt_pk_bf16(v, v) & 0xffffu);
-                        if (sl < 8 || (sl >= 16 && sl < 24)) unsafeAtomicAdd(KSQ + (size_t)(sl < 8 ? sl : sl - 8) * MQ + M + VPAD + lane, v * v); } }
+                    if (lane < 16) { const float v = mine * RSTD1[M + VPAD + lane]; QKV[((size_t)hd * MQ + M + VPAD + lane) * 128 + (c & 127)] = (bf16_t)(pg8::cvt_pk_bf16(v, v) & 0xffffu); } }
             }
             __syncthreads();
         }
@@ -663,27 +657,26 @@
         { const float* q1 = p.in[4]; const float* k1 = p.in[5]; const float* q2 = p.in[6]; const float* k2 = p.in[7];
           float s1 = q1[lane] * k1[lane] + q1[lane + 64] * k1[lane + 64], s2 = q2[lane] * k2[lane] + q2[lane + 64] * k2[lane + 64];
           s1 = wave_sum(s1); s2 = wave_sum(s2); lam = __expf(s1) - __expf(s2) + 0.2f; lam = __uint_as_float(__builtin_amdgcn_readfirstlane(__float_as_uint(lam))); }
-        const float* g_subln = p.in[8];
-        float* scrT = (float*)(ws + WS_SCR + (size_t)bx * 262144); float* scrD = scrT + 32768;
+        float* scrT = (float*)(ws + WS_SCR + (size_t)bx * 262144);
         float* tabw = (float*)(lds + att::LDS_TAB);
-        constexpr int NITEM = 1536;
+        constexpr int NITEM = 2048, NDIFF = 1024;
         unsigned* qctr = (unsigned*)(ws + WS_QCTR);
         float* red = (float*)(lds + att::LDS_TAB + 8256 * 4);
         auto grab = [&]() -> int { if (wid == 0 && fresh_lane() == 0) red[16] = __uint_as_float(atomicAdd(qctr, 1u)); __syncthreads();
                                    const int v = __builtin_amdgcn_readfirstlane((int)__float_as_uint(red[16])); __syncthreads(); return v; };
         auto desc = [&](int item, int ps) -> att::Blk {
             att::Blk r;
-            if (item >= 512) { const int j = item - 512, h = j >> 7, b = (j >> 5) & 3, qb = 31 - (j & 31);
+            if (item >= NDIFF) { const int j = item - NDIFF, h = j >> 7, b = (j >> 5) & 3, qb = 31 - (j & 31);
                 const size_t rb = (size_t)b * SEQ + 256 * qb; r.P0 = 64 + 256 * qb; r.mode = 0; r.s2 = 0.f;
                 r.Q = QKV + ((size_t)(24 + h) * MQ + rb) * 128; r.K = QKV + ((size_t)(32 + h) * MQ + (size_t)b * SEQ) * 128 - 64 * 128; r.V = QKV + ((size_t)(40 + h) * MQ + (size_t)b * SEQ) * 128 - 64 * 128;
                 r.K0 = QKV + ((size_t)(32 + h) * MQ + M) * 128; r.V0 = QKV + ((size_t)(40 + h) * MQ + M) * 128;
                 r.O = OF + rb * 1024 + h * 128; }
-            else { const int h = 3 - (item >> 7), b = (item >> 5) & 3, qb = 31 - (item & 31), e = ps >> 1, c = ps & 1;
-                const size_t rb = (size_t)b * SEQ + 256 * qb; r.P0 = 64 + 256 * qb; r.mode = (c == 0) ? 1 : (e == 0 ? 2 : 3);
+            else { const int h = 3 - (item >> 8), b = (item >> 6) & 3, qb = 31 - ((item >> 1) & 31), e = item & 1, c = ps;
+                const size_t rb = (size_t)b * SEQ + 256 * qb; r.P0 = 64 + 256 * qb; r.mode = 1 + c;
                 r.s2 = 2.0f * 11.313708498984761f * (h == 0 ? 0.25f : h == 1 ? 0.0625f : h == 2 ? 0.015625f : 0.00390625f);
                 r.Q = QKV + ((size_t)(2 * h + c) * MQ + rb) * 128; r.K = QKV + ((size_t)(8 + 2 * h + c) * MQ + (size_t)b * SEQ) * 128 - 64 * 128; r.V = QKV + ((size_t)(16 + 2 * h + e) * MQ + (size_t)b * SEQ) * 128 - 64 * 128;
                 r.K0 = QKV + ((size_t)(8 + 2 * h + c) * MQ + M) * 128; r.V0 = QKV + ((size_t)(16 + 2 * h + e) * MQ + M) * 128;
-                r.O = OA + rb * 1024 + h * 256; }
+                r.O = OA + rb * 1024 + h * 256 + e * 128; }
             return r; };
         int item = grab();
         if (item < NITEM) {
@@ -691,18 +684,18 @@
             { const att::Blk first = desc(item, 0); att::attn_prime(first, (char*)lds, S, wid * 64 + fresh_lane()); }
             while (item < NITEM) {
               const int item_next = grab();
-              const int np = item < 512 ? 4 : 1;
+              const int np = item < NDIFF ? 2 : 1;
               for (int ps = 0; ps < np; ++ps) {
                 const att::Blk cur = desc(item, ps);
                 const bf16_t* nxtQ = (ps + 1 < np) ? desc(item, ps + 1).Q : (item_next < NITEM ? desc(item_next, 0).Q : cur.Q);
                 const int tt = wid * 64 + fresh_lane(), ln_ = tt & 63;
                 float km = 0.f;
                 { const int nk = cur.P0 + 256;
-                  if (item >= 512) { const int j = item - 512, h = j >> 7, b = (j >> 5) & 3; const float* cm = CUM + (size_t)(b * 8 + h) * LB; const float cref = cm[cur.P0];
+                  if (item >= NDIFF) { const int j = item - NDIFF, h = j >> 7, b = (j >> 5) & 3; const float* cm = CUM + (size_t)(b * 8 + h) * LB; const float cref = cm[cur.P0];
                       const float* kq = KSQ + (size_t)(8 + h) * MQ;
-                      for (int k = tt; k < nk; k += 512) { tabw[k] = cref - cm[k]; km = fmaxf(km, kq[k < 64 ? M + k : b * SEQ + k - 64]); } }
-                  else { const int h = 3 - (item >> 7), b = (item >> 5) & 3, c = ps & 1; const float sl = 0.5f * cur.s2; const float* kq = KSQ + (size_t)(2 * h + c) * MQ;
-                      for (int k = tt; k < nk; k += 512) { tabw[k] = sl * (float)(k - cur.P0); km = fmaxf(km, kq[k < 64 ? M + k : b * SEQ + k - 64]); } } }
+                      for (int k = tt; k < nk; k += 512) { tabw[k] = cref - cm[k]; km = fmaxf(km, k < 64 ? metak2(cur.K0, k) : kq[b * SEQ + k - 64]); } }
+                  else { const int h = 3 - (item >> 8), b = (item >> 6) & 3, c = ps; const float sl = 0.5f * cur.s2; const float* kq = KSQ + (size_t)(2 * h + c) * MQ;
+                      for (int k = tt; k < nk; k += 512) { tabw[k] = sl * (float)(k - cur.P0); km = fmaxf(km, k < 64 ? metak2(cur.K0, k) : kq[b * SEQ + k - 64]); } } }
                 float qs = 0.f;
 #pragma unroll
                 for (int d0 = 0; d0 < 8; ++d0) { f32x4 a, b2; unpack8(*reinterpret_cast<const u32x4*>(&S.qr[d0]), a, b2); qs += (a[0] * a[0] + a[1] * a[1]) + (a[2] * a[2] + a[3] * a[3]) + (b2[0] * b2[0] + b2[1] * b2[1]) + (b2[2] * b2[2] + b2[3] * b2[3]); }
@@ -719,13 +712,23 @@
                   int lo_ = 0, hi_2 = (cur.P0 + 255) / 64;
                   while (lo_ < hi_2) { const int mid = (lo_ + hi_2) >> 1; if (tabw[64 * mid + 63] < thr) lo_ = mid + 1; else hi_2 = mid; }
                   j_lo = __builtin_amdgcn_readfirstlane(lo_); }
-                att::attn_block(cur, nxtQ, (char*)lds, S, lam, scrT, scrD, g_subln, wid * 64 + fresh_lane(), j_lo);
+                att::attn_block(cur, nxtQ, (char*)lds, S, lam, scrT, OA, SSQA, wid * 64 + fresh_lane(), j_lo);
               }
               item = item_next;
             }
         }
         asm volatile("s_waitcnt vmcnt(0)" ::: "memory");
         __syncthreads();
+        grid.sync();
+        { const int ln2 = fresh_lane(), h = ln2 >> 4; const float* g_subln = p.in[8];
+          f32x4 gq[4];
+#pragma unroll
+          for (int q = 0; q < 4; ++q) gq[q] = *(const f32x4*)(g_subln + (ln2 & 15) * 16 + q * 4) * 0.8f;
+          for (int row = bx * 8 + wid; row < M; row += G * 8) {
+              const float rn = __builtin_amdgcn_rsqf((SSQA[(size_t)row * 8 + 2 * h] + SSQA[(size_t)row * 8 + 2 * h + 1]) * (1.0f / 256.0f) + 1e-5f);
+              bf16_t* d = OA + (size_t)row * 1024 + ln2 * 16;
+              f32x4 a0, a1, a2, a3; unpack8(*(const u32x4*)d, a0, a1); unpack8(*(const u32x4*)(d + 8), a2, a3);
+              *(u32x4*)d = pack8u(a0 * rn * gq[0], a1 * rn * gq[1]); *(u32x4*)(d + 8) = pack8u(a2 * rn * gq[2], a3 * rn * gq[3]); } }
     }
     SEAM(2);
 
@@ -765,7 +768,10 @@
         for (int i = 0; i < 8; ++i) gv[i] = *(const f32x4*)(gfin + i * 256 + lane * 4);
         for (int orow = bx * 8 + wid; orow < NBATCH * SEQ; orow += G * 8) {
             const int row = orow;
-            const float rs = __builtin_amdgcn_rsqf(SSQ3[row] * (1.0f / 2048.0f) + 1e-6f);
+            float sq = 0.f;
+#pragma unroll
+            for (int t = 0; t < 8; ++t) sq += SSQ3[(size_t)t * M + row];
+            const float rs = __builtin_amdgcn_rsqf(sq * (1.0f / 2048.0f) + 1e-6f);
             float* d = p.out + (size_t)orow * DM + lane * 4;
 #pragma unroll
             for (int i = 0; i < 8; ++i) { const f32x4 v = *(const f32x4*)(d + i * 256); *(f32x4*)(d + i * 256) = v * rs * gv[i]; }
```
